# Performance work log

Measured on AMD Instinct MI355X. Metric: run time of the kernel, lower is better.

## Reference

```python
"""One inference step (DEPTH layers) of a hybrid streaming encoder trunk.

Each layer (sandwich RMSNorm around every sub-layer):
  h = x + 0.5 * post1(SwiGLU_1(pre1(x)))                 macaron half-step FFN
  n = pre_mix(h); [z_a | x_b] = n @ w_in                  one combined input projection
  a = gMLP spatial gating over 128-position chunks       (4 head groups x 128 ch)
  b = S5 diagonal complex SSM + half-GLU                  (32 groups x 16 ch, P=64)
  h = h + post_mix(concat(norm(a), norm(b)) @ w_out)      one output projection
  y = h + 0.5 * post2(SwiGLU_2(pre2(h)))                 macaron half-step FFN

Inputs:
  x_prompt (BATCH, SEQ, D_MODEL): first SEQ frames of BATCH new streams.
  x_sample (DEC_BATCH, DEC_SEQ, D_MODEL): next frames of DEC_BATCH running streams
     (positions PAST_LEN..PAST_LEN+DEC_SEQ-1; PAST_LEN is a multiple of 128).
  state_ssm_re, state_ssm_im (DEPTH, DEC_BATCH, B_GROUPS, B_STATE): carried S5 state.
  followed by the per-layer weights (leading DEPTH axis).

Returns the tuple
  (y_prompt (BATCH, SEQ, D_MODEL),
   y_sample (DEC_BATCH, DEC_SEQ, D_MODEL),
   state_ssm_re_prompt (DEPTH, BATCH, B_GROUPS, B_STATE),
   state_ssm_im_prompt (DEPTH, BATCH, B_GROUPS, B_STATE),
   state_ssm_re_sample (DEPTH, DEC_BATCH, B_GROUPS, B_STATE),
   state_ssm_im_sample (DEPTH, DEC_BATCH, B_GROUPS, B_STATE),
   state_gmlp_v_sample (DEPTH, DEC_BATCH, DEC_SEQ, A_WIDTH))
The prompt leaves no gMLP rows (SEQ ends on a 128-chunk boundary); the sample
frames open a new 128-chunk, so their normalised v rows are the new gMLP state.
"""
import math
import jax, jax.numpy as jnp
from jax import lax

D_MODEL = 1024
BATCH = 2
SEQ = 16384
DEPTH = 1
DEC_BATCH = 8
DEC_SEQ = 16

CHUNK = 64
D_FF = 2816
A_WIDTH = 512
A_HEADS = 4
A_HEAD_DIM = A_WIDTH // A_HEADS
A_CHUNK = 128
B_WIDTH = 512
B_GROUP = 16
B_GROUPS = B_WIDTH // B_GROUP
B_STATE = 64
D_MIX = A_WIDTH + B_WIDTH
D_IN = 2 * A_WIDTH + B_WIDTH
EPS = 1e-6
DT_MIN = 1e-3
DT_MAX = 1e-1


def _rmsnorm(x, g):
    xf = x.astype(jnp.float32)
    y = xf * lax.rsqrt(jnp.mean(xf * xf, axis=-1, keepdims=True) + EPS)
    return (y * g.astype(jnp.float32)).astype(x.dtype)


def _swiglu(x, w_gate, w_up, w_down):
    return (jax.nn.silu(x @ w_gate) * (x @ w_up)) @ w_down


def _gmlp_mixer(z, g_v, w_s, b_s):
    bsz, length, _ = z.shape
    z = jax.nn.gelu(z)
    u, v = jnp.split(z, 2, axis=-1)
    v = _rmsnorm(v.reshape(bsz, length, A_HEADS, A_HEAD_DIM), g_v.reshape(A_HEADS, A_HEAD_DIM))
    c = min(length, A_CHUNK)
    mask = jnp.tril(jnp.ones((c, c), dtype=bool))
    ws = jnp.where(mask, w_s[:, :c, :c], 0)
    vc = v.reshape(bsz, length // c, c, A_HEADS, A_HEAD_DIM)
    s = jnp.einsum('hts,bnshd->bnthd', ws, vc) + b_s[:, :c].T[None, None, :, :, None]
    out = u * s.reshape(bsz, length, A_WIDTH)
    return out, v.reshape(bsz, length, A_WIDTH)


def _s5_mixer(xb, s0, lam_re, lam_im, log_dt, b_re, b_im, c_re, c_im, d_skip, w_glu, b_glu):
    bsz, length, _ = xb.shape
    f32 = jnp.float32
    lam = lax.complex(lam_re.astype(f32), lam_im.astype(f32))
    dt = jnp.exp(log_dt.astype(f32))[:, None]
    lam_bar = jnp.exp(lam * dt)
    b_bar = ((lam_bar - 1.0) / lam)[:, :, None] * lax.complex(b_re.astype(f32), b_im.astype(f32))
    c_mat = lax.complex(c_re.astype(f32), c_im.astype(f32))
    u = xb.astype(f32).reshape(bsz, length, B_GROUPS, B_GROUP)
    bu = jnp.einsum('gpn,blgn->blgp', b_bar, u.astype(jnp.complex64))
    bu = bu.at[:, 0].add(lam_bar[None] * s0)
    a = jnp.broadcast_to(lam_bar, bu.shape)

    def combine(left, right):
        a_l, b_l = left
        a_r, b_r = right
        return a_l * a_r, a_r * b_l + b_r

    _, states = lax.associative_scan(combine, (a, bu), axis=1)
    y = jnp.einsum('gnp,blgp->blgn', c_mat, states).real + d_skip.astype(f32).reshape(B_GROUPS, B_GROUP) * u
    y = jax.nn.gelu(y.reshape(bsz, length, B_WIDTH))
    y = y * jax.nn.sigmoid(y @ w_glu.astype(f32) + b_glu.astype(f32))
    return y.astype(xb.dtype), states[:, -1]


def _layer(x, s0, g_ffn1_pre, w_ffn1_gate, w_ffn1_up, w_ffn1_down, g_ffn1_post,
           g_mix_pre, w_in, gmlp_g_v, gmlp_w_s, gmlp_b_s,
           s5_lam_re, s5_lam_im, s5_log_dt, s5_b_re, s5_b_im, s5_c_re, s5_c_im, s5_d,
           s5_w_glu, s5_b_glu, g_a_out, g_b_out, w_out, g_mix_post,
           g_ffn2_pre, w_ffn2_gate, w_ffn2_up, w_ffn2_down, g_ffn2_post):
    h = x + 0.5 * _rmsnorm(_swiglu(_rmsnorm(x, g_ffn1_pre), w_ffn1_gate, w_ffn1_up, w_ffn1_down), g_ffn1_post)
    proj = _rmsnorm(h, g_mix_pre) @ w_in
    a_out, v_rows = _gmlp_mixer(proj[..., :2 * A_WIDTH], gmlp_g_v, gmlp_w_s, gmlp_b_s)
    b_out, s_last = _s5_mixer(proj[..., 2 * A_WIDTH:], s0, s5_lam_re, s5_lam_im, s5_log_dt,
                              s5_b_re, s5_b_im, s5_c_re, s5_c_im, s5_d, s5_w_glu, s5_b_glu)
    mixed = jnp.concatenate([_rmsnorm(a_out, g_a_out), _rmsnorm(b_out, g_b_out)], axis=-1) @ w_out
    h = h + _rmsnorm(mixed, g_mix_post)
    h = h + 0.5 * _rmsnorm(_swiglu(_rmsnorm(h, g_ffn2_pre), w_ffn2_gate, w_ffn2_up, w_ffn2_down), g_ffn2_post)
    return h, v_rows, s_last


def setup_inputs(seed: int = 0) -> dict:
    key = jax.random.key(seed)
    ks = iter(jax.random.split(key, 64))
    f32 = jnp.float32

    def nrm(shape, scale):
        return scale * jax.random.normal(next(ks), shape, f32)

    def gain(n):
        return 1.0 + nrm((DEPTH, n), 0.02)

    L = DEPTH
    inp = {}
    inp['x_prompt'] = nrm((BATCH, SEQ, D_MODEL), 1.0)
    inp['x_sample'] = nrm((DEC_BATCH, DEC_SEQ, D_MODEL), 1.0)
    inp['state_ssm_re'] = nrm((L, DEC_BATCH, B_GROUPS, B_STATE), 0.1)
    inp['state_ssm_im'] = nrm((L, DEC_BATCH, B_GROUPS, B_STATE), 0.1)
    inp['g_ffn1_pre'] = gain(D_MODEL)
    inp['w_ffn1_gate'] = nrm((L, D_MODEL, D_FF), D_MODEL ** -0.5)
    inp['w_ffn1_up'] = nrm((L, D_MODEL, D_FF), D_MODEL ** -0.5)
    inp['w_ffn1_down'] = nrm((L, D_FF, D_MODEL), D_FF ** -0.5)
    inp['g_ffn1_post'] = gain(D_MODEL)
    inp['g_mix_pre'] = gain(D_MODEL)
    inp['w_in'] = nrm((L, D_MODEL, D_IN), D_MODEL ** -0.5)
    inp['gmlp_g_v'] = gain(A_WIDTH)
    inp['gmlp_w_s'] = nrm((L, A_HEADS, A_CHUNK, A_CHUNK), A_CHUNK ** -0.5)
    inp['gmlp_b_s'] = 1.0 + nrm((L, A_HEADS, A_CHUNK), 0.02)
    inp['s5_lam_re'] = -0.5 + nrm((L, B_GROUPS, B_STATE), 0.01)
    inp['s5_lam_im'] = jnp.pi * jnp.arange(B_STATE, dtype=f32) + nrm((L, B_GROUPS, B_STATE), 0.01)
    inp['s5_log_dt'] = jax.random.uniform(next(ks), (L, B_GROUPS), f32, math.log(DT_MIN), math.log(DT_MAX))
    inp['s5_b_re'] = nrm((L, B_GROUPS, B_STATE, B_GROUP), (2.0 * B_GROUP) ** -0.5)
    inp['s5_b_im'] = nrm((L, B_GROUPS, B_STATE, B_GROUP), (2.0 * B_GROUP) ** -0.5)
    inp['s5_c_re'] = nrm((L, B_GROUPS, B_GROUP, B_STATE), (2.0 * B_STATE) ** -0.5)
    inp['s5_c_im'] = nrm((L, B_GROUPS, B_GROUP, B_STATE), (2.0 * B_STATE) ** -0.5)
    inp['s5_d'] = nrm((L, B_WIDTH), 1.0)
    inp['s5_w_glu'] = nrm((L, B_WIDTH, B_WIDTH), B_WIDTH ** -0.5)
    inp['s5_b_glu'] = nrm((L, B_WIDTH), 0.02)
    inp['g_a_out'] = gain(A_WIDTH)
    inp['g_b_out'] = gain(B_WIDTH)
    inp['w_out'] = nrm((L, D_MIX, D_MODEL), D_MIX ** -0.5)
    inp['g_mix_post'] = gain(D_MODEL)
    inp['g_ffn2_pre'] = gain(D_MODEL)
    inp['w_ffn2_gate'] = nrm((L, D_MODEL, D_FF), D_MODEL ** -0.5)
    inp['w_ffn2_up'] = nrm((L, D_MODEL, D_FF), D_MODEL ** -0.5)
    inp['w_ffn2_down'] = nrm((L, D_FF, D_MODEL), D_FF ** -0.5)
    inp['g_ffn2_post'] = gain(D_MODEL)
    return inp


def reference(x_prompt, x_sample, state_ssm_re, state_ssm_im,
              g_ffn1_pre, w_ffn1_gate, w_ffn1_up, w_ffn1_down, g_ffn1_post,
              g_mix_pre, w_in, gmlp_g_v, gmlp_w_s, gmlp_b_s,
              s5_lam_re, s5_lam_im, s5_log_dt, s5_b_re, s5_b_im, s5_c_re, s5_c_im, s5_d,
              s5_w_glu, s5_b_glu, g_a_out, g_b_out, w_out, g_mix_post,
              g_ffn2_pre, w_ffn2_gate, w_ffn2_up, w_ffn2_down, g_ffn2_post):
    if x_sample.shape[1] > CHUNK:
        raise ValueError('a later-chunk request holds at most CHUNK frames')
    weights = (g_ffn1_pre, w_ffn1_gate, w_ffn1_up, w_ffn1_down, g_ffn1_post,
               g_mix_pre, w_in, gmlp_g_v, gmlp_w_s, gmlp_b_s,
               s5_lam_re, s5_lam_im, s5_log_dt, s5_b_re, s5_b_im, s5_c_re, s5_c_im, s5_d,
               s5_w_glu, s5_b_glu, g_a_out, g_b_out, w_out, g_mix_post,
               g_ffn2_pre, w_ffn2_gate, w_ffn2_up, w_ffn2_down, g_ffn2_post)
    y_p, y_s = x_prompt, x_sample
    fin_p_list, fin_s_list, v_s_list = [], [], []
    for l in range(DEPTH):
        lw = [w[l] for w in weights]
        s0_p = jnp.zeros((x_prompt.shape[0], B_GROUPS, B_STATE), jnp.complex64)
        s0_s = lax.complex(state_ssm_re[l].astype(jnp.float32), state_ssm_im[l].astype(jnp.float32))
        y_p, _, fin_p = _layer(y_p, s0_p, *lw)
        y_s, v_s, fin_s = _layer(y_s, s0_s, *lw)
        fin_p_list.append(fin_p)
        fin_s_list.append(fin_s)
        v_s_list.append(v_s)
    fin_p = jnp.stack(fin_p_list)
    fin_s = jnp.stack(fin_s_list)
    sdt = state_ssm_re.dtype
    state_ssm_re_prompt = fin_p.real.astype(sdt)
    state_ssm_im_prompt = fin_p.imag.astype(sdt)
    state_ssm_re_sample = fin_s.real.astype(sdt)
    state_ssm_im_sample = fin_s.imag.astype(sdt)
    state_gmlp_v_sample = jnp.stack(v_s_list)
    return (y_p, y_s, state_ssm_re_prompt, state_ssm_im_prompt, state_ssm_re_sample, state_ssm_im_sample, state_gmlp_v_sample)
```

## Files before the change

### kernel.hip

```cpp
#include <hip/hip_runtime.h>
#include <hip/hip_cooperative_groups.h>
#include <cstdio>
#include <cstdint>
namespace cg = cooperative_groups;
__device__ __forceinline__ int fresh_tid() { int t = (int)threadIdx.x; asm volatile("" : "+v"(t)); return t; }
namespace pg8 {
#define PG8_LAS __attribute__((address_space(3)))
typedef unsigned short bf16_t;
typedef short bf16x8 __attribute__((ext_vector_type(8)));
typedef float f32x4 __attribute__((ext_vector_type(4)));
typedef unsigned u32x4 __attribute__((ext_vector_type(4)));
constexpr int BM = 256, BK = 64, HALF = 128, HTB = HALF * BK * 2  , STAGE_BYTES = 8 * HTB, NXCD = 8, WGM = 8;

__host__ __device__ __forceinline__ int lds_byte(int r, int c) { const int st = (r >> 4) * 2 + (c >> 5), rr = r & 15, cc = c & 31, ob = rr * 64 + cc * 2; return st * 1024 + (ob ^ (((ob >> 9) & 1) << 5)); }
__host__ __device__ __forceinline__ void stage_rc(int b, int& R, int& C) { const int st = b / 1024, sb = b % 1024, swz = sb ^ (((sb >> 9) & 1) << 5); R = (st >> 1) * 16 + swz / 64; C = (st & 1) * 32 + (swz % 64) / 2; }
__host__ __device__ __forceinline__ int perm32(int rho) { const int n = rho >> 4, i = rho & 15; return 8 * (i >> 2) + 4 * n + (i & 3); }

struct Unit { int pm, pn; };
struct Gemm { const bf16_t* A; const bf16_t* Bt; int M, N, K; };

struct StaticOrder {
    int nM, nN, nwg, G, c;
    __host__ __device__ void init(int M, int N, int G_, int c_) { nM = M / BM; nN = N / BM; nwg = nM * nN; G = G_; c = c_; }
    __host__ __device__ bool next(int i, Unit& u) const {
        const long L = (long)i * G + c; if (L >= nwg) return false;
        int wgid = (int)L; { const int q = nwg / NXCD, r = nwg % NXCD, xcd = wgid % NXCD, off = wgid / NXCD; wgid = (xcd < r ? xcd * (q + 1) : r * (q + 1) + (xcd - r) * q) + off; }
        const int nig = WGM * nN, gid = wgid / nig, fm = gid * WGM, gsz = (nM - fm) < WGM ? (nM - fm) : WGM;
        u.pm = fm + ((wgid % nig) % gsz); u.pn = (wgid % nig) / gsz; return true;
    }
    __device__ __forceinline__ void a_ready(const Unit&) const {}
    __device__ __forceinline__ void done(const Unit&) const {}
};

__device__ __forceinline__ unsigned cvt_pk_bf16(float lo, float hi) { unsigned r; asm volatile("v_cvt_pk_bf16_f32 %0, %1, %2" : "=v"(r) : "v"(lo), "v"(hi)); return r; }
__device__ __forceinline__ float bf_lo(unsigned w) { return __uint_as_float(w << 16); }
__device__ __forceinline__ float bf_hi(unsigned w) { return __uint_as_float(w & 0xffff0000u); }
__device__ __forceinline__ float sigmoid_f(float x) { return __builtin_amdgcn_rcpf(1.0f + __expf(-x)); }
__device__ __forceinline__ float silu_f(float x) { return x * sigmoid_f(x); }
__device__ __forceinline__ float gelu_t(float x) { const float u = 1.5957691216057308f * (x + 0.044715f * x * x * x); return x * sigmoid_f(u); }

struct EpiSwiglu {
    static constexpr bool PERM = true, AFTER_DRAIN = false;
    bf16_t* O; int ldc;
    __device__ __forceinline__ void operator()(const f32x4 (&acc)[2][2][4][2], const Unit& u, int wr, int wc, int fr, int fq) const {
        const int row0 = u.pm * BM + wr * 64 + fr; const int col0 = u.pn * HALF + wc * 32 + 8 * fq;
#pragma unroll
        for (int ai = 0; ai < 2; ++ai)
#pragma unroll
            for (int m = 0; m < 4; ++m) {
                bf16_t* rowp = O + (size_t)(row0 + ai * HALF + m * 16) * ldc + col0;
                const f32x4 g0 = acc[ai][0][m][0], g1 = acc[ai][0][m][1], u0 = acc[ai][1][m][0], u1 = acc[ai][1][m][1];
                u32x4 w;
                w.x = cvt_pk_bf16(silu_f(g0[0]) * u0[0], silu_f(g0[1]) * u0[1]); w.y = cvt_pk_bf16(silu_f(g0[2]) * u0[2], silu_f(g0[3]) * u0[3]);
                w.z = cvt_pk_bf16(silu_f(g1[0]) * u1[0], silu_f(g1[1]) * u1[1]); w.w = cvt_pk_bf16(silu_f(g1[2]) * u1[2], silu_f(g1[3]) * u1[3]);
                *(u32x4*)rowp = w;
            }
    }
};
template <int MODE> struct EpiBf16 {
    static constexpr bool PERM = true, AFTER_DRAIN = false;
    bf16_t* O; int ldc; int act_cols; const float* bias; const bf16_t* Y; int ldy;
    __device__ __forceinline__ void operator()(const f32x4 (&acc)[2][2][4][2], const Unit& u, int wr, int wc, int fr, int fq) const {
        const int row0 = u.pm * BM + wr * 64 + fr; const int col0 = u.pn * BM + wc * 32 + 8 * fq;
#pragma unroll
        for (int bj = 0; bj < 2; ++bj) {
            const int col = col0 + bj * HALF;
            f32x4 b0 = (f32x4){0.f, 0.f, 0.f, 0.f}, b1 = b0;
            if (MODE == 2) { b0 = *(const f32x4*)(bias + col); b1 = *(const f32x4*)(bias + col + 4); }
            const bool act = (MODE == 1) && (col < act_cols);
#pragma unroll
            for (int ai = 0; ai < 2; ++ai)
#pragma unroll
                for (int m = 0; m < 4; ++m) {
                    const size_t row = (size_t)(row0 + ai * HALF + m * 16);
                    f32x4 v0 = acc[ai][bj][m][0], v1 = acc[ai][bj][m][1];
                    if (MODE == 1) { if (act) {
#pragma unroll
                        for (int j = 0; j < 4; ++j) { v0[j] = gelu_t(v0[j]); v1[j] = gelu_t(v1[j]); } } }
                    if (MODE == 2) {
                        const u32x4 y = *(const u32x4*)(Y + row * ldy + col);
                        v0 = v0 + b0; v1 = v1 + b1;
                        v0[0] = bf_lo(y.x) * sigmoid_f(v0[0]); v0[1] = bf_hi(y.x) * sigmoid_f(v0[1]); v0[2] = bf_lo(y.y) * sigmoid_f(v0[2]); v0[3] = bf_hi(y.y) * sigmoid_f(v0[3]);
                        v1[0] = bf_lo(y.z) * sigmoid_f(v1[0]); v1[1] = bf_hi(y.z) * sigmoid_f(v1[1]); v1[2] = bf_lo(y.w) * sigmoid_f(v1[2]); v1[3] = bf_hi(y.w) * sigmoid_f(v1[3]);
                    }
                    u32x4 w; w.x = cvt_pk_bf16(v0[0], v0[1]); w.y = cvt_pk_bf16(v0[2], v0[3]); w.z = cvt_pk_bf16(v1[0], v1[1]); w.w = cvt_pk_bf16(v1[2], v1[3]);
                    *(u32x4*)(O + row * ldc + col) = w;
                }
        }
    }
};

struct EpiNull {
    static constexpr bool PERM = true, AFTER_DRAIN = false;
    bf16_t* O;
    __device__ __forceinline__ void operator()(const f32x4 (&acc)[2][2][4][2], const Unit& u, int wr, int wc, int fr, int fq) const {
        float s = 0.f;
#pragma unroll
        for (int ai = 0; ai < 2; ++ai)
#pragma unroll
            for (int bj = 0; bj < 2; ++bj)
#pragma unroll
                for (int m = 0; m < 4; ++m)
#pragma unroll
                    for (int n = 0; n < 2; ++n) s += (acc[ai][bj][m][n][0] + acc[ai][bj][m][n][1]) + (acc[ai][bj][m][n][2] + acc[ai][bj][m][n][3]);
        if (s == 12345.678f) O[u.pm + wr + wc + fr + fq] = 1;
    }
};
template <class Epi, class Sched, bool ALIGN_EPI = false, bool SP2 = false>
__device__ __forceinline__ void gemm_phase(PG8_LAS unsigned char* lds, const Gemm g, const Sched& S, const Epi& E) {
    const int tid = fresh_tid(), wid = __builtin_amdgcn_readfirstlane(tid >> 6), lane = tid & 63, wr = wid >> 2, wc = wid & 3, fr = lane & 15, fq = lane >> 4;
    const int K = g.K, nt = K / BK;
    unsigned voffA[2], voffB[2];
#pragma unroll
    for (int i = 0; i < 2; ++i) { int R, C; stage_rc(tid * 16 + i * 8192, R, C); const int Rb = Epi::PERM ? ((R & ~31) + perm32(R & 31)) : R;
        voffA[i] = (unsigned)(R * K + C) * 2u; voffB[i] = (unsigned)(Rb * K + C) * 2u; }
    const size_t kstep = (size_t)(BK * 2);
    const size_t hstep = (size_t)HALF * K * 2;
    const size_t tstep = 2 * hstep;
    const unsigned ldsw = (unsigned)wid * 1024u;
    const int aoff = lds_byte(wr * 64 + fr, fq * 8), boff = lds_byte(wc * 32 + fr, fq * 8);
#define PG8_SA(b, h) (((b) * 2 + (h)) * HTB)
#define PG8_SB(b, h) ((4 + (b) * 2 + (h)) * HTB)
#define PG8_STAGE(bufoff, gbase, voff) do { _Pragma("unroll") for (int _i = 0; _i < 2; ++_i) \
        __builtin_amdgcn_global_load_lds((const unsigned*)((const char*)(gbase) + (voff)[_i]), (PG8_LAS unsigned*)(lds + (bufoff) + ldsw + _i * 8192), 16, 0, 0); } while (0)
#define PG8_LDA(dst, b, h) do { _Pragma("unroll") for (int m = 0; m < 4; ++m) _Pragma("unroll") for (int k = 0; k < 2; ++k) dst[m][k] = *(const PG8_LAS bf16x8*)(lds + PG8_SA(b, h) + aoff + m * 2048 + k * 1024); } while (0)
#define PG8_LDB(dst, b, h) do { _Pragma("unroll") for (int n = 0; n < 2; ++n) _Pragma("unroll") for (int k = 0; k < 2; ++k) dst[n][k] = *(const PG8_LAS bf16x8*)(lds + PG8_SB(b, h) + boff + n * 2048 + k * 1024); } while (0)
#define PG8_MMA(ai, bj, At, Bt) do { __builtin_amdgcn_s_setprio(1); _Pragma("unroll") for (int m = 0; m < 4; ++m) _Pragma("unroll") for (int n = 0; n < 2; ++n) _Pragma("unroll") for (int k = 0; k < 2; ++k) \
        acc[ai][bj][m][n] = __builtin_amdgcn_mfma_f32_16x16x32_bf16(Bt[n][k], At[m][k], acc[ai][bj][m][n], 0, 0, 0); __builtin_amdgcn_s_setprio(0); } while (0)
#define PG8_WAIT_V(n) asm volatile("s_waitcnt vmcnt(" #n ")" ::: "memory")
#define PG8_WAIT_L(n) asm volatile("s_waitcnt lgkmcnt(" #n ")" ::: "memory")
#define PG8_BAR __builtin_amdgcn_s_barrier()
#define PG8_SCHED __builtin_amdgcn_sched_barrier(0)
    Unit cur, nxt; int ui = 0;
    if (!S.next(0, cur)) return;
    f32x4 acc[2][2][4][2];
#pragma unroll
    for (int a = 0; a < 2; ++a)
#pragma unroll
        for (int b = 0; b < 2; ++b)
#pragma unroll
            for (int m = 0; m < 4; ++m)
#pragma unroll
                for (int n = 0; n < 2; ++n) acc[a][b][m][n] = (f32x4){0.f, 0.f, 0.f, 0.f};
    bf16x8 At[4][2], B0[2][2], B1[2][2];
    const char* cA = (const char*)g.A + (size_t)cur.pm * tstep; const char* cB = (const char*)g.Bt + (size_t)cur.pn * tstep;
    S.a_ready(cur);
    if constexpr (SP2) {
        PG8_STAGE(PG8_SB(0, 0), cB, voffB); PG8_STAGE(PG8_SB(0, 1), cB + hstep, voffB); PG8_STAGE(PG8_SA(0, 0), cA, voffA); PG8_STAGE(PG8_SA(0, 1), cA + hstep, voffA);
        if (wr == 1) PG8_BAR;
        PG8_WAIT_V(2); PG8_BAR;
        PG8_STAGE(PG8_SB(1, 0), cB + kstep, voffB); PG8_STAGE(PG8_SA(1, 0), cA + kstep, voffA); PG8_STAGE(PG8_SB(1, 1), cB + hstep + kstep, voffB);
        PG8_WAIT_V(6); PG8_BAR;
    } else {
        PG8_STAGE(PG8_SB(0, 0), cB, voffB); PG8_STAGE(PG8_SA(0, 0), cA, voffA); PG8_STAGE(PG8_SB(0, 1), cB + hstep, voffB); PG8_STAGE(PG8_SA(0, 1), cA + hstep, voffA);
        if (wr == 1) PG8_BAR;
        PG8_WAIT_V(4); PG8_BAR;
        PG8_STAGE(PG8_SB(1, 0), cB + kstep, voffB); PG8_STAGE(PG8_SA(1, 0), cA + kstep, voffA); PG8_STAGE(PG8_SB(1, 1), cB + hstep + kstep, voffB);
        PG8_WAIT_V(6); PG8_BAR;
    }
    for (;;) {
        const bool has_next = S.next(ui + 1, nxt);
        const char* nA = has_next ? (const char*)g.A + (size_t)nxt.pm * tstep : cA; const char* nB = has_next ? (const char*)g.Bt + (size_t)nxt.pn * tstep : cB;
        for (int t = 0; t < nt; t += 2) {
            const bool last = (t == nt - 2);
            const char* a1 = cA + (size_t)(t + 1) * kstep;
            const char* a2 = last ? nA : cA + (size_t)(t + 2) * kstep; const char* b2 = last ? nB : cB + (size_t)(t + 2) * kstep;
            const char* a3 = a2 + kstep; const char* b3 = b2 + kstep;
            if (last && has_next) S.a_ready(nxt);
            if constexpr (SP2) {
            PG8_LDB(B0, 0, 0); PG8_LDB(B1, 0, 1); PG8_SCHED; PG8_LDA(At, 0, 0); PG8_STAGE(PG8_SA(1, 1), a1 + hstep, voffA);
            PG8_WAIT_V(8); PG8_WAIT_L(0); PG8_BAR; PG8_MMA(0, 0, At, B0); PG8_MMA(0, 1, At, B1); PG8_BAR; PG8_SCHED;
            PG8_LDA(At, 0, 1); PG8_STAGE(PG8_SB(0, 0), b2, voffB); PG8_STAGE(PG8_SB(0, 1), b2 + hstep, voffB); PG8_STAGE(PG8_SA(0, 0), a2, voffA);
            PG8_WAIT_V(8); PG8_WAIT_L(0); PG8_BAR; PG8_MMA(1, 0, At, B0); PG8_MMA(1, 1, At, B1); PG8_BAR; PG8_SCHED;
            PG8_LDB(B0, 1, 0); PG8_LDB(B1, 1, 1); PG8_SCHED; PG8_LDA(At, 1, 0); PG8_STAGE(PG8_SA(0, 1), a2 + hstep, voffA);
            PG8_WAIT_V(8); PG8_WAIT_L(0); PG8_BAR; PG8_MMA(0, 0, At, B0); PG8_MMA(0, 1, At, B1); PG8_BAR; PG8_SCHED;
            PG8_LDA(At, 1, 1); PG8_STAGE(PG8_SB(1, 0), b3, voffB); PG8_STAGE(PG8_SB(1, 1), b3 + hstep, voffB); PG8_STAGE(PG8_SA(1, 0), a3, voffA);
            PG8_WAIT_V(8); PG8_WAIT_L(0); PG8_BAR; PG8_MMA(1, 0, At, B0); PG8_MMA(1, 1, At, B1); PG8_BAR; PG8_SCHED;
            } else {
            PG8_LDB(B0, 0, 0); PG8_SCHED; PG8_LDA(At, 0, 0); PG8_STAGE(PG8_SA(1, 1), a1 + hstep, voffA);
            PG8_WAIT_L(8); PG8_BAR; PG8_WAIT_L(0); PG8_MMA(0, 0, At, B0); PG8_BAR; PG8_SCHED;
            PG8_LDB(B1, 0, 1); PG8_STAGE(PG8_SB(0, 0), b2, voffB);
            PG8_BAR; PG8_WAIT_L(0); PG8_MMA(0, 1, At, B1); PG8_BAR;
            PG8_LDA(At, 0, 1); PG8_STAGE(PG8_SA(0, 0), a2, voffA);
            PG8_BAR; PG8_WAIT_L(0); PG8_MMA(1, 0, At, B0); PG8_BAR; PG8_SCHED;
            PG8_STAGE(PG8_SB(0, 1), b2 + hstep, voffB);
            PG8_WAIT_V(6); PG8_BAR; PG8_MMA(1, 1, At, B1); PG8_BAR;
            PG8_LDB(B0, 1, 0); PG8_SCHED; PG8_LDA(At, 1, 0); PG8_STAGE(PG8_SA(0, 1), a2 + hstep, voffA);
            PG8_WAIT_L(8); PG8_BAR; PG8_WAIT_L(0); PG8_MMA(0, 0, At, B0); PG8_BAR; PG8_SCHED;
            PG8_LDB(B1, 1, 1); PG8_STAGE(PG8_SB(1, 0), b3, voffB);
            PG8_BAR; PG8_WAIT_L(0); PG8_MMA(0, 1, At, B1); PG8_BAR;
            PG8_LDA(At, 1, 1); PG8_STAGE(PG8_SA(1, 0), a3, voffA);
            PG8_BAR; PG8_WAIT_L(0); PG8_MMA(1, 0, At, B0); PG8_BAR; PG8_SCHED;
            PG8_STAGE(PG8_SB(1, 1), b3 + hstep, voffB);
            PG8_WAIT_V(6); PG8_BAR; PG8_MMA(1, 1, At, B1); PG8_BAR;
            }
        }
        if constexpr (ALIGN_EPI) { if (wr == 0) PG8_BAR; }
        if constexpr (!Epi::AFTER_DRAIN) { E(acc, cur, wr, wc, fr, fq); S.done(cur); }
        if (!has_next) break;
#pragma unroll
        for (int a = 0; a < 2; ++a)
#pragma unroll
            for (int b = 0; b < 2; ++b)
#pragma unroll
                for (int m = 0; m < 4; ++m)
#pragma unroll
                    for (int n = 0; n < 2; ++n) acc[a][b][m][n] = (f32x4){0.f, 0.f, 0.f, 0.f};
        cur = nxt; cA = nA; cB = nB; ++ui;
        if constexpr (ALIGN_EPI) { if (wr == 1) PG8_BAR; }
    }
    PG8_WAIT_V(0);
    if constexpr (!ALIGN_EPI) { if (wr == 0) PG8_BAR; }
    PG8_BAR;
    if constexpr (Epi::AFTER_DRAIN) { E.fused(acc, cur, wr, wc, fr, fq, lds, wid, lane); S.done(cur); }
#undef PG8_SA
#undef PG8_SB
#undef PG8_STAGE
#undef PG8_LDA
#undef PG8_LDB
#undef PG8_MMA
#undef PG8_WAIT_V
#undef PG8_WAIT_L
#undef PG8_BAR
#undef PG8_SCHED
}
}

constexpr int DM = 1024, SEQ = 16384, NBATCH = 2, MPROMPT = NBATCH * SEQ, DEC_B = 8, DEC_S = 16;
constexpr int M = MPROMPT + DEC_B * DEC_S;
constexpr int MPAD = 33024;
constexpr int DFF = 2816, DIN = 1536, AW = 512, BWD = 512, NG = 32, NP = 64, GN = 16;
constexpr int NTILE = M / 128;
constexpr float EPS = 1e-6f;
constexpr int NWAVES = 8, NTHREADS = 512;
constexpr int RR = 4;

constexpr size_t MiB = 1u << 20;
constexpr size_t WS_WGU1 = 1 * MiB, WS_WD1 = 12 * MiB, WS_WIN = 18 * MiB, WS_WGLU = 21 * MiB, WS_WOUT = 22 * MiB, WS_WGU2 = 24 * MiB, WS_WD2 = 35 * MiB;
constexpr size_t WS_WEFF = 41 * MiB, WS_BB = 42 * MiB, WS_CM = 42 * MiB + 131072, WS_LAM = 42 * MiB + 262144, WS_RS = 42 * MiB + 524288, WS_E = 43 * MiB;
constexpr size_t WS_XN = 48 * MiB, WS_D = 113 * MiB, WS_H = 178 * MiB, WS_Z = 178 * MiB, WS_YB = 275 * MiB, WS_MIX = 356 * MiB, WS_CR = 421 * MiB, WS_END = 426 * MiB;
static_assert(WS_XN + (size_t)MPAD * DM * 2 <= WS_D && WS_D + (size_t)MPAD * DM * 2 <= WS_H && WS_H + (size_t)MPAD * DFF * 2 <= WS_MIX, "ws map");
static_assert(WS_Z + (size_t)MPAD * DIN * 2 <= WS_YB && WS_YB + (size_t)MPAD * BWD * 2 <= WS_H + (size_t)MPAD * DFF * 2 && WS_MIX + (size_t)MPAD * DM * 2 <= WS_CR && WS_CR + (size_t)NTILE * NG * NP * 8 <= WS_END, "ws map 2");
static_assert(WS_E + (size_t)NTILE * NG * NP * 8 <= WS_XN, "ws map 3");

constexpr size_t OFF_Y = 0, OFF_SRE_P = (size_t)M * DM, OFF_SIM_P = OFF_SRE_P + NBATCH * NG * NP, OFF_SRE_S = OFF_SIM_P + NBATCH * NG * NP,
                 OFF_SIM_S = OFF_SRE_S + DEC_B * NG * NP, OFF_V_S = OFF_SIM_S + DEC_B * NG * NP;

constexpr int GEMM_LDS = 131072;
constexpr int S5_ROW = 132;
constexpr int S5_WAVE_BYTES = 32 * S5_ROW * 4;
constexpr int VT_STRIDE = 136;
constexpr int LDS_BYTES = 147456;
static_assert(NWAVES * (S5_WAVE_BYTES + 1024) <= LDS_BYTES - 64 && 128 * VT_STRIDE * 2 + 4096 <= LDS_BYTES - 64, "lds map");

#define LAS __attribute__((address_space(3)))
typedef unsigned short bf16;
typedef float v4f __attribute__((ext_vector_type(4)));
typedef float v2f __attribute__((ext_vector_type(2)));
typedef float v16f __attribute__((ext_vector_type(16)));
typedef unsigned v4u __attribute__((ext_vector_type(4)));
typedef unsigned v2u __attribute__((ext_vector_type(2)));
typedef short bfx8 __attribute__((ext_vector_type(8)));
#define LDS_FENCE() asm volatile("s_waitcnt lgkmcnt(0)" ::: "memory")

using pg8::cvt_pk_bf16; using pg8::bf_lo; using pg8::bf_hi; using pg8::gelu_t;

__device__ __forceinline__ float wave_sum(float v) {
#pragma unroll
    for (int o = 1; o < 64; o <<= 1) v += __shfl_xor(v, o);
    return v;
}
__device__ __forceinline__ unsigned cvt_pk_nv(float lo, float hi) { unsigned r; asm("v_cvt_pk_bf16_f32 %0, %1, %2" : "=v"(r) : "v"(lo), "v"(hi)); return r; }
__device__ __forceinline__ bf16 f2bf(float f) { return (bf16)(cvt_pk_nv(f, 0.f) & 0xffffu); }


__device__ __forceinline__ double dexp(double x) {
    const double y = x * (1.0 / 256.0); double t = 1.0;
#pragma unroll
    for (int i = 12; i >= 1; --i) t = 1.0 + t * y * (1.0 / (double)i);
#pragma unroll
    for (int i = 0; i < 8; ++i) t = t * t;
    return t;
}
__device__ __forceinline__ void dsincos(double x, double& s, double& c) {
    const double twopi = 6.283185307179586476925286766559;
    const double k = rint(x * (1.0 / twopi)); const double r = x - k * twopi, r2 = r * r;
    double ts = r, tc = 1.0; s = r; c = 1.0;
#pragma unroll
    for (int i = 1; i <= 15; ++i) { tc = -tc * r2 * (1.0 / (double)((2 * i - 1) * (2 * i))); ts = -ts * r2 * (1.0 / (double)((2 * i) * (2 * i + 1))); c += tc; s += ts; }
}

typedef const float* cfp_t;
typedef __attribute__((address_space(4))) cfp_t const* kin_t;
__device__ __forceinline__ const float* karg_in(int i) {
    auto k = __builtin_amdgcn_kernarg_segment_ptr();
    asm volatile("" : "+s"(k));
    return ((kin_t)k)[i];
}
struct Ctx {
    __device__ __forceinline__ const float* in(int i) const { return karg_in(i); }
    __device__ __forceinline__ float* out() const { return (float*)karg_in(33); }
    __device__ __forceinline__ unsigned char* ws() const { return (unsigned char*)karg_in(34); }
#define WSP(name, T, off) __device__ __forceinline__ T* name() const { return (T*)(ws() + (off)); }
    WSP(Wgu1, bf16, WS_WGU1) WSP(Wd1, bf16, WS_WD1) WSP(Win, bf16, WS_WIN) WSP(Wglu, bf16, WS_WGLU) WSP(Wout, bf16, WS_WOUT) WSP(Wgu2, bf16, WS_WGU2) WSP(Wd2, bf16, WS_WD2)
    WSP(Weff, bf16, WS_WEFF) WSP(BB, bf16, WS_BB) WSP(CM, bf16, WS_CM) WSP(XN, bf16, WS_XN) WSP(D, bf16, WS_D) WSP(H, bf16, WS_H) WSP(Z, bf16, WS_Z) WSP(YB, bf16, WS_YB) WSP(MIX, bf16, WS_MIX)
    WSP(LAM, float, WS_LAM) WSP(E, float, WS_E) WSP(RS, float, WS_RS)
#undef WSP
};

__device__ __forceinline__ void p0_transpose_item(const float* W, const float* gk, int N, bf16* WT, int K, int k0, int n0, int drow0, LAS float* scr, int lane) {
    float wv[32];
#pragma unroll
    for (int i = 0; i < 32; ++i) wv[i] = W[(size_t)(k0 + 2 * i + (lane >> 5)) * N + n0 + (lane & 31)];
    if (gk) {
#pragma unroll
        for (int i = 0; i < 32; ++i) wv[i] *= gk[k0 + 2 * i + (lane >> 5)];
    }
#pragma unroll
    for (int i = 0; i < 32; ++i) scr[(2 * i + (lane >> 5)) * 33 + (lane & 31)] = wv[i];
    LDS_FENCE();
    const int c = lane & 7;
#pragma unroll
    for (int j = 0; j < 4; ++j) { const int n = (lane >> 3) + 8 * j; const LAS float* s = scr + (8 * c) * 33 + n;
        v4u o; o.x = cvt_pk_bf16(s[0 * 33], s[1 * 33]); o.y = cvt_pk_bf16(s[2 * 33], s[3 * 33]); o.z = cvt_pk_bf16(s[4 * 33], s[5 * 33]); o.w = cvt_pk_bf16(s[6 * 33], s[7 * 33]);
        *(v4u*)(WT + (size_t)(drow0 + n) * K + k0 + 8 * c) = o; }
    LDS_FENCE();
}
__device__ __forceinline__ void p0_matrix_item(const float* W, const float* gk, int K, int N, bf16* WT, int mode, int item, LAS float* scr, int lane) {
    const int nblk = N / 32, kb = item / nblk, nb = item % nblk, n0 = 32 * nb;
    const int drow0 = (mode == 0) ? n0 : (256 * (n0 / 128) + (n0 % 128) + (mode == 2 ? 128 : 0));
    p0_transpose_item(W, gk, N, WT, K, 64 * kb, n0, drow0, scr, lane);
}
__device__ __forceinline__ const float* xrow_ptr(const Ctx& C, int row) { return row < MPROMPT ? C.in(0) + (size_t)row * DM : C.in(1) + (size_t)(row - MPROMPT) * DM; }

__device__ __forceinline__ v4f ld4_f32(const float* p) { return *(const v4f*)p; }
__device__ __forceinline__ v4f ld4_bf16(const bf16* p) { const v2u w = *(const v2u*)p; return (v4f){bf_lo(w.x), bf_hi(w.x), bf_lo(w.y), bf_hi(w.y)}; }
__device__ __forceinline__ void st4_bf16(bf16* p, v4f o) { v2u w; w.x = cvt_pk_nv(o.x, o.y); w.y = cvt_pk_nv(o.z, o.w); *(v2u*)p = w; }
__device__ __forceinline__ float ssq4(v4f v) { return (v.x * v.x + v.y * v.y) + (v.z * v.z + v.w * v.w); }
template <int R>
__device__ __forceinline__ void rows_x0(const Ctx& C, int m0, int stride, int lane) {
    v4f v[R][4]; float ss[R]; int mr[R]; bool ok[R];
#pragma unroll
    for (int r = 0; r < R; ++r) { mr[r] = m0 + r * stride; ok[r] = mr[r] < M; const float* x = xrow_ptr(C, ok[r] ? mr[r] : m0);
#pragma unroll
        for (int j = 0; j < 4; ++j) v[r][j] = ld4_f32(x + 4 * lane + 256 * j); }
    bf16* XN = C.XN();
#pragma unroll
    for (int r = 0; r < R; ++r) { float s = 0.f;
#pragma unroll
        for (int j = 0; j < 4; ++j) s += ssq4(v[r][j]);
        ss[r] = s; }
#pragma unroll
    for (int r = 0; r < R; ++r) ss[r] = rsqrtf(wave_sum(ss[r]) * (1.f / DM) + EPS);
#pragma unroll
    for (int r = 0; r < R; ++r)
#pragma unroll
        for (int j = 0; j < 4; ++j) if (ok[r]) st4_bf16(XN + (size_t)mr[r] * DM + 4 * lane + 256 * j, v[r][j] * ss[r]);
}
template <int R, bool BASE_F32, bool OUT_F32>
__device__ __forceinline__ void rows_res(const Ctx& C, int m0, int stride, const float* gpost, float scale, int lane) {
    v4f d[R][4], b[R][4]; int mr[R]; bool ok[R]; float r1[R];
    const bf16* D = C.D(); bf16* XN = C.XN();
#pragma unroll
    for (int r = 0; r < R; ++r) { mr[r] = m0 + r * stride; ok[r] = mr[r] < M; const int mm = ok[r] ? mr[r] : m0;
#pragma unroll
        for (int j = 0; j < 4; ++j) d[r][j] = ld4_bf16(D + (size_t)mm * DM + 4 * lane + 256 * j);
        if (BASE_F32) { const float* x = xrow_ptr(C, mm);
#pragma unroll
            for (int j = 0; j < 4; ++j) b[r][j] = ld4_f32(x + 4 * lane + 256 * j);
        } else { const float inv = C.RS()[mm];
#pragma unroll
            for (int j = 0; j < 4; ++j) b[r][j] = ld4_bf16(XN + (size_t)mm * DM + 4 * lane + 256 * j) * inv;
        } }
#pragma unroll
    for (int r = 0; r < R; ++r) { float s = 0.f;
#pragma unroll
        for (int j = 0; j < 4; ++j) s += ssq4(d[r][j]);
        r1[r] = s; }
#pragma unroll
    for (int r = 0; r < R; ++r) r1[r] = rsqrtf(wave_sum(r1[r]) * (1.f / DM) + EPS) * scale;
#pragma unroll
    for (int j = 0; j < 4; ++j) { const v4f gp = ld4_f32(gpost + 4 * lane + 256 * j);
#pragma unroll
        for (int r = 0; r < R; ++r) d[r][j] = b[r][j] + d[r][j] * r1[r] * gp; }
    if (OUT_F32) { float* Y = C.out();
#pragma unroll
        for (int r = 0; r < R; ++r)
#pragma unroll
            for (int j = 0; j < 4; ++j) if (ok[r]) *(v4f*)(Y + (size_t)mr[r] * DM + 4 * lane + 256 * j) = d[r][j];
    } else { float* rs = C.RS(); float t[R];
#pragma unroll
        for (int r = 0; r < R; ++r) { float s = 0.f;
#pragma unroll
            for (int j = 0; j < 4; ++j) s += ssq4(d[r][j]);
            t[r] = s; }
#pragma unroll
        for (int r = 0; r < R; ++r) t[r] = wave_sum(t[r]) * (1.f / DM) + EPS;
#pragma unroll
        for (int r = 0; r < R; ++r) { const float rstd = rsqrtf(t[r]);
#pragma unroll
            for (int j = 0; j < 4; ++j) if (ok[r]) st4_bf16(XN + (size_t)mr[r] * DM + 4 * lane + 256 * j, d[r][j] * rstd);
            if (lane == 0 && ok[r]) rs[mr[r]] = sqrtf(t[r]); }
    }
}
__device__ __forceinline__ void row_norm512(bf16* row, const float* g, int lane) {
    const v4u w = *(const v4u*)(row + 8 * lane);
    float v[8] = {bf_lo(w.x), bf_hi(w.x), bf_lo(w.y), bf_hi(w.y), bf_lo(w.z), bf_hi(w.z), bf_lo(w.w), bf_hi(w.w)};
    float s = 0.f;
#pragma unroll
    for (int i = 0; i < 8; ++i) s += v[i] * v[i];
    const float r = rsqrtf(wave_sum(s) * (1.f / 512.f) + EPS);
    const v4f g0 = *(const v4f*)(g + 8 * lane), g1 = *(const v4f*)(g + 8 * lane + 4);
    v4u o; o.x = cvt_pk_bf16(v[0] * r * g0.x, v[1] * r * g0.y); o.y = cvt_pk_bf16(v[2] * r * g0.z, v[3] * r * g0.w);
    o.z = cvt_pk_bf16(v[4] * r * g1.x, v[5] * r * g1.y); o.w = cvt_pk_bf16(v[6] * r * g1.z, v[7] * r * g1.w);
    *(v4u*)(row + 8 * lane) = o;
}

__device__ __forceinline__ void p0_prologue(const Ctx& C, LAS unsigned char* lds, int wave, int lane, int tid) {
    LAS float* scr = (LAS float*)(lds + wave * 16384);
    const int gw = blockIdx.x * NWAVES + wave, NGW = gridDim.x * NWAVES;
    constexpr int I_GU = (DM / 64) * (DFF / 32), I_D = (DFF / 64) * (DM / 32), I_IN = (DM / 64) * (DIN / 32), I_GLU = (BWD / 64) * (BWD / 32), I_OUT = (DM / 64) * (DM / 32);
    constexpr int NITEMS = 4 * I_GU + 2 * I_D + I_IN + I_GLU + I_OUT;
    for (int it = gw; it < NITEMS; it += NGW) {
        int r = it;
        if (r < I_GU) { p0_matrix_item(C.in(5), C.in(4), DM, DFF, C.Wgu1(), 1, r, scr, lane); continue; } r -= I_GU;
        if (r < I_GU) { p0_matrix_item(C.in(6), C.in(4), DM, DFF, C.Wgu1(), 2, r, scr, lane); continue; } r -= I_GU;
        if (r < I_GU) { p0_matrix_item(C.in(29), C.in(28), DM, DFF, C.Wgu2(), 1, r, scr, lane); continue; } r -= I_GU;
        if (r < I_GU) { p0_matrix_item(C.in(30), C.in(28), DM, DFF, C.Wgu2(), 2, r, scr, lane); continue; } r -= I_GU;
        if (r < I_D) { p0_matrix_item(C.in(7), nullptr, DFF, DM, C.Wd1(), 0, r, scr, lane); continue; } r -= I_D;
        if (r < I_D) { p0_matrix_item(C.in(31), nullptr, DFF, DM, C.Wd2(), 0, r, scr, lane); continue; } r -= I_D;
        if (r < I_IN) { p0_matrix_item(C.in(10), C.in(9), DM, DIN, C.Win(), 0, r, scr, lane); continue; } r -= I_IN;
        if (r < I_GLU) { p0_matrix_item(C.in(22), nullptr, BWD, BWD, C.Wglu(), 0, r, scr, lane); continue; } r -= I_GLU;
        p0_matrix_item(C.in(26), nullptr, DM, DM, C.Wout(), 0, r, scr, lane);
    }
    for (int m = gw; m < M; m += 4 * NGW) rows_x0<4>(C, m, NGW, lane);
    const int gt = blockIdx.x * NTHREADS + tid, NGT = gridDim.x * NTHREADS;
    for (int idx = (tid < 8 ? blockIdx.x * 8 + tid : NG * NP); idx < NG * NP; idx += gridDim.x * 8) {
        const int g = idx / NP, p = idx % NP;
        const double lr = (double)C.in(14)[idx], li = (double)C.in(15)[idx], dt = dexp((double)C.in(16)[g]);
        double s1, c1, s8, c8; dsincos(li * dt, s1, c1); dsincos(li * dt * 128.0, s8, c8);
        const double er = dexp(lr * dt), lbr = er * c1, lbi = er * s1;
        const double e8 = dexp(lr * dt * 128.0), l8r = e8 * c8, l8i = e8 * s8;
        C.LAM()[0 * 2048 + idx] = (float)lbr; C.LAM()[1 * 2048 + idx] = (float)lbi; C.LAM()[2 * 2048 + idx] = (float)l8r; C.LAM()[3 * 2048 + idx] = (float)l8i;
        const double a = lbr - 1.0, b = lbi, den = lr * lr + li * li, cr = (a * lr + b * li) / den, ci = (b * lr - a * li) / den;
        for (int n = 0; n < GN; ++n) {
            const double br = (double)C.in(17)[(size_t)idx * GN + n], bi = (double)C.in(18)[(size_t)idx * GN + n];
            C.BB()[((size_t)g * 128 + 2 * p) * GN + n] = f2bf((float)(cr * br - ci * bi));
            C.BB()[((size_t)g * 128 + 2 * p + 1) * GN + n] = f2bf((float)(cr * bi + ci * br));
            C.CM()[((size_t)g * GN + n) * 128 + 2 * p] = f2bf(C.in(19)[((size_t)g * GN + n) * NP + p]);
            C.CM()[((size_t)g * GN + n) * 128 + 2 * p + 1] = f2bf(-C.in(20)[((size_t)g * GN + n) * NP + p]);
        }
    }
    for (int idx = gt; idx < 2 * 4 * 128 * 128; idx += NGT) {
        const int s = idx & 127, t = (idx >> 7) & 127, h = (idx >> 14) & 3, mode = idx >> 16;
        float v;
        if (mode == 0) v = (s <= t) ? C.in(12)[((size_t)h * 128 + t) * 128 + s] : 0.f;
        else v = ((s >> 4) == (t >> 4) && (s & 15) <= (t & 15)) ? C.in(12)[((size_t)h * 128 + (t & 15)) * 128 + (s & 15)] : 0.f;
        C.Weff()[idx] = f2bf(v);
    }
}

template <bool PASS2>
__device__ __forceinline__ void s5_tile(const Ctx& C, int T, int sb_lo, int sb_hi, LAS unsigned char* lds, int wave, int lane) {
    const bool sample = (T == NTILE - 1);
    const int r0 = T * 128;
    LAS float* BU = (LAS float*)(lds + wave * S5_WAVE_BYTES);
    LAS bf16* UL = (LAS bf16*)(lds + NWAVES * S5_WAVE_BYTES + wave * 1024);
    float* CR = (float*)(C.ws() + WS_CR) + ((size_t)T * NG + wave * 4) * NP * 2;
    const int tl = lane & 31, hh = lane >> 5, fr = lane & 15, kq = lane >> 4;
    const float* LAM = C.LAM();
    const bf16* Zb = C.Z() + (size_t)1024 + 64 * wave;
    if (PASS2 && !sample) {
        const int k = T & 127, tb = T - k;
        float cr[4], ci[4], l8r[4], l8i[4];
#pragma unroll
        for (int gi = 0; gi < 4; ++gi) { cr[gi] = 0.f; ci[gi] = 0.f; l8r[gi] = LAM[2 * 2048 + (wave * 4 + gi) * 64 + lane]; l8i[gi] = LAM[3 * 2048 + (wave * 4 + gi) * 64 + lane]; }
        const v2f* Ep = (const v2f*)C.E() + ((size_t)tb * NG + wave * 4) * NP + lane;
        const int nb = (k + 15) >> 4, j0 = k - 16 * nb;
        for (int jb = 0; jb < nb; ++jb) {
#pragma unroll
            for (int u = 0; u < 16; ++u) {
                const int j = j0 + 16 * jb + u; const bool ok = j >= 0; const int jc = ok ? j : 0;
#pragma unroll
                for (int gi = 0; gi < 4; ++gi) { v2f e = Ep[(size_t)jc * NG * NP + gi * NP]; if (!ok) e = (v2f){0.f, 0.f};
                    const float nr = fmaf(l8r[gi], cr[gi], fmaf(-l8i[gi], ci[gi], e.x)), ni = fmaf(l8r[gi], ci[gi], fmaf(l8i[gi], cr[gi], e.y)); cr[gi] = nr; ci[gi] = ni; }
            }
        }
#pragma unroll
        for (int gi = 0; gi < 4; ++gi) *(v2f*)(CR + (gi * 64 + lane) * 2) = (v2f){cr[gi], ci[gi]};
        asm volatile("s_waitcnt vmcnt(0)" ::: "memory");
    }
    bfx8 ac[4], q1[4], q2[4], q3[4];
#pragma unroll
    for (int sb = 0; sb < 4; ++sb) { const bf16* zp = Zb + (size_t)(r0 + 32 * sb + tl) * DIN + 8 * hh;
        ac[sb] = *(const bfx8*)(zp); q1[sb] = *(const bfx8*)(zp + 16); q2[sb] = *(const bfx8*)(zp + 32); q3[sb] = *(const bfx8*)(zp + 48); }
    for (int gi = 0; gi < 4; ++gi) {
        const int g = wave * 4 + gi;
        const float lr = LAM[0 * 2048 + g * 64 + lane], li = LAM[1 * 2048 + g * 64 + lane];
        bfx8 bb[4];
#pragma unroll
        for (int cb = 0; cb < 4; ++cb) bb[cb] = *(const bfx8*)(C.BB() + ((size_t)(g * 128 + cb * 32 + tl)) * GN + 8 * hh);
        float sr = 0.f, si = 0.f;
        bfx8 cm[4]; float dsk = 0.f;
        if (PASS2) {
#pragma unroll
            for (int ks = 0; ks < 4; ++ks) cm[ks] = *(const bfx8*)(C.CM() + ((size_t)(g * GN + fr)) * 128 + 32 * ks + 8 * kq);
            dsk = C.in(21)[16 * g + fr];
            if (!sample) { const v2f c0 = *(const v2f*)(CR + (gi * 64 + lane) * 2); sr = c0.x; si = c0.y; }
        }
#pragma unroll
        for (int sb = 0; sb < 4; ++sb) {
            if (sb < sb_lo || sb >= sb_hi) continue;
            const int rb0 = r0 + 32 * sb;
            const bfx8 a = ac[sb];
            if (PASS2) *(LAS bfx8*)(UL + tl * 16 + 8 * hh) = a;
#pragma unroll
            for (int cb = 0; cb < 4; ++cb) {
                v16f acc;
#pragma unroll
                for (int r = 0; r < 16; ++r) acc[r] = 0.f;
                acc = __builtin_amdgcn_mfma_f32_32x32x16_bf16(bb[cb], a, acc, 0, 0, 0);
#pragma unroll
                for (int rg = 0; rg < 4; ++rg) *(LAS v4f*)(BU + tl * S5_ROW + cb * 32 + 8 * rg + 4 * hh) = (v4f){acc[4 * rg], acc[4 * rg + 1], acc[4 * rg + 2], acc[4 * rg + 3]};
            }
            LDS_FENCE();
            {
                v2f bu[32];
#pragma unroll
                for (int t = 0; t < 32; ++t) bu[t] = *(const LAS v2f*)(BU + t * S5_ROW + 2 * lane);
                v2f s0a = (v2f){0.f, 0.f}, s0b = s0a;
                if (sample) { const size_t o0 = ((size_t)(2 * sb) * NG + g) * NP + lane, o1 = o0 + (size_t)NG * NP;
                    s0a = (v2f){C.in(2)[o0], C.in(3)[o0]}; s0b = (v2f){C.in(2)[o1], C.in(3)[o1]}; }
                LDS_FENCE();
#pragma unroll
                for (int t = 0; t < 32; ++t) {
                    if (sample && t == 0) { sr = s0a.x; si = s0a.y; }
                    if (sample && t == 16) { sr = s0b.x; si = s0b.y; }
                    const float nr = fmaf(lr, sr, fmaf(-li, si, bu[t].x)), ni = fmaf(lr, si, fmaf(li, sr, bu[t].y));
                    sr = nr; si = ni;
                    if (PASS2) {
                        *(LAS unsigned*)(BU + t * S5_ROW + lane) = cvt_pk_nv(sr, si);
                        if (sample && (t & 15) == 15) { const int seq = 2 * sb + (t >> 4);
                            C.out()[OFF_SRE_S + ((size_t)seq * NG + g) * NP + lane] = sr; C.out()[OFF_SIM_S + ((size_t)seq * NG + g) * NP + lane] = si; }
                    }
                }
            }
            LDS_FENCE();
            if (PASS2) {
#pragma unroll
                for (int rb = 0; rb < 2; ++rb) {
                    v4f acc = (v4f){0.f, 0.f, 0.f, 0.f};
#pragma unroll
                    for (int ks = 0; ks < 4; ++ks) {
                        const bfx8 sa = *(const LAS bfx8*)((const LAS unsigned char*)BU + (16 * rb + fr) * (S5_ROW * 4) + (32 * ks + 8 * kq) * 2);
                        acc = __builtin_amdgcn_mfma_f32_16x16x32_bf16(sa, cm[ks], acc, 0, 0, 0);
                    }
#pragma unroll
                    for (int r = 0; r < 4; ++r) {
                        LAS bf16* up = UL + (16 * rb + 4 * kq + r) * 16 + fr;
                        const float u = __uint_as_float((unsigned)(*up) << 16);
                        *up = f2bf(gelu_t(acc[r] + dsk * u));
                    }
                }
                LDS_FENCE();
                const v4u yv = *(const LAS v4u*)(UL + lane * 8);
                *(v4u*)(C.YB() + (size_t)(rb0 + (lane >> 1)) * BWD + 16 * g + 8 * (lane & 1)) = yv;
                LDS_FENCE();
            }
        }
        if (!PASS2) { v2f* Ep = (v2f*)C.E() + ((size_t)T * NG + g) * NP + lane; *Ep = (v2f){sr, si}; }
        else if (!sample && (T & 127) == 127) { const int b = T >> 7;
            C.out()[OFF_SRE_P + ((size_t)b * NG + g) * NP + lane] = sr; C.out()[OFF_SIM_P + ((size_t)b * NG + g) * NP + lane] = si; }
#pragma unroll
        for (int sb = 0; sb < 4; ++sb) { ac[sb] = q1[sb]; q1[sb] = q2[sb]; q2[sb] = q3[sb]; }
    }
}

__device__ __forceinline__ void gmlp_tile(const Ctx& C, int T, LAS unsigned char* lds, int wave, int lane, int tid) {
    const int mode = (T == NTILE - 1) ? 1 : 0;
    const int r0 = T * 128;
    LAS bf16* VT = (LAS bf16*)lds;
    LAS float* SSQ = (LAS float*)(lds + 128 * VT_STRIDE * 2);
    const int tb = wave & 3, dh = wave >> 2, tl = lane & 31, hh = lane >> 5;
    const int t = 32 * tb + tl;
    unsigned outp[4][2][8]; float ssq = 0.f;
    const bf16* zt = C.Z() + (size_t)(r0 + t) * DIN;
    const int row = tid >> 2, q = tid & 3;
    const bf16* vsrc = C.Z() + (size_t)(r0 + row) * DIN + 512 + q * 32;
    const bf16* Weff = C.Weff();
    v4u vraw[4];
#pragma unroll
    for (int i = 0; i < 4; ++i) vraw[i] = *(const v4u*)(vsrc + 8 * i);
#pragma unroll
    for (int h = 0; h < 4; ++h) {
        bfx8 wf[8];
        const bf16* wrow = Weff + ((size_t)(mode * 4 + h) * 128 + t) * 128 + 8 * hh;
#pragma unroll
        for (int ks = 0; ks < 8; ++ks) wf[ks] = *(const bfx8*)(wrow + 16 * ks);
        v2u uw[2][4];
#pragma unroll
        for (int dbi = 0; dbi < 2; ++dbi)
#pragma unroll
            for (int rg = 0; rg < 4; ++rg) uw[dbi][rg] = *(const v2u*)(zt + h * 128 + 32 * (2 * dh + dbi) + 8 * rg + 4 * hh);
        const float bias = C.in(13)[h * 128 + (mode ? (t & 15) : t)];
        __syncthreads();
        {
            float v[32]; float s = 0.f;
#pragma unroll
            for (int i = 0; i < 4; ++i) { const v4u w = vraw[i];
                v[8 * i + 0] = bf_lo(w.x); v[8 * i + 1] = bf_hi(w.x); v[8 * i + 2] = bf_lo(w.y); v[8 * i + 3] = bf_hi(w.y);
                v[8 * i + 4] = bf_lo(w.z); v[8 * i + 5] = bf_hi(w.z); v[8 * i + 6] = bf_lo(w.w); v[8 * i + 7] = bf_hi(w.w); }
            if (h < 3) {
#pragma unroll
                for (int i = 0; i < 4; ++i) vraw[i] = *(const v4u*)(vsrc + (h + 1) * 128 + 8 * i);
            }
#pragma unroll
            for (int i = 0; i < 32; ++i) s += v[i] * v[i];
            s += __shfl_xor(s, 1); s += __shfl_xor(s, 2);
            const float r = rsqrtf(s * (1.f / 128.f) + EPS);
            const float* gv = C.in(11) + h * 128 + q * 32;
#pragma unroll
            for (int i = 0; i < 32; ++i) { v[i] = v[i] * r * gv[i]; VT[(q * 32 + i) * VT_STRIDE + row] = f2bf(v[i]); }
            if (mode) { float* ov = C.out() + OFF_V_S + (size_t)row * AW + h * 128 + q * 32;
#pragma unroll
                for (int i = 0; i < 8; ++i) *(v4f*)(ov + 4 * i) = (v4f){v[4 * i], v[4 * i + 1], v[4 * i + 2], v[4 * i + 3]}; }
        }
        __syncthreads();
#pragma unroll
        for (int dbi = 0; dbi < 2; ++dbi) {
            const int db = 2 * dh + dbi;
            v16f acc;
#pragma unroll
            for (int r = 0; r < 16; ++r) acc[r] = 0.f;
#pragma unroll
            for (int ks = 0; ks < 8; ++ks) {
                const bfx8 va = *(const LAS bfx8*)(VT + (32 * db + tl) * VT_STRIDE + 16 * ks + 8 * hh);
                acc = __builtin_amdgcn_mfma_f32_32x32x16_bf16(va, wf[ks], acc, 0, 0, 0);
            }
#pragma unroll
            for (int rg = 0; rg < 4; ++rg) {
                const v2u u2 = uw[dbi][rg];
                const float o0 = bf_lo(u2.x) * (acc[4 * rg + 0] + bias), o1 = bf_hi(u2.x) * (acc[4 * rg + 1] + bias);
                const float o2 = bf_lo(u2.y) * (acc[4 * rg + 2] + bias), o3 = bf_hi(u2.y) * (acc[4 * rg + 3] + bias);
                ssq += (o0 * o0 + o1 * o1) + (o2 * o2 + o3 * o3);
                outp[h][dbi][2 * rg] = cvt_pk_bf16(o0, o1); outp[h][dbi][2 * rg + 1] = cvt_pk_bf16(o2, o3);
            }
        }
    }
    ssq += __shfl_xor(ssq, 32);
    if (hh == 0) SSQ[t * 2 + dh] = ssq;
    __syncthreads();
    const float rstd = rsqrtf((SSQ[t * 2] + SSQ[t * 2 + 1]) * (1.f / 512.f) + EPS);
    bf16* orow = C.MIX() + (size_t)(r0 + t) * DM;
    const float* gap = C.in(24);
#pragma unroll
    for (int h = 0; h < 4; ++h)
#pragma unroll
        for (int dbi = 0; dbi < 2; ++dbi)
#pragma unroll
            for (int rg = 0; rg < 4; ++rg) {
                const int c = h * 128 + 32 * (2 * dh + dbi) + 8 * rg + 4 * hh;
                const v4f ga = *(const v4f*)(gap + c);
                const unsigned w0 = outp[h][dbi][2 * rg], w1 = outp[h][dbi][2 * rg + 1];
                v2u o; o.x = cvt_pk_bf16(bf_lo(w0) * rstd * ga.x, bf_hi(w0) * rstd * ga.y); o.y = cvt_pk_bf16(bf_lo(w1) * rstd * ga.z, bf_hi(w1) * rstd * ga.w);
                *(v2u*)(orow + c) = o;
            }
    __syncthreads();
}

#define FTID const int ftid_ = fresh_tid()
#define TID (ftid_)
#define LANE (ftid_ & 63)
#define WAVE (__builtin_amdgcn_readfirstlane(ftid_ >> 6))
#define GSZ ((int)gridDim.x)
#define BX ((int)blockIdx.x)
#define GWV (BX * NWAVES + WAVE)
#define NGWV (GSZ * NWAVES)
constexpr size_t WS_CTL = 0, CTL_ZERO_BYTES = 16384;
constexpr int MISC_OFF = LDS_BYTES - 64;
#define XB_TMO      128
#define XB_XCNT(j)  (256  + 64 * (j))
#define XB_XSUB(j)  (1280 + 64 * (j))
#define XB_XGEN(j)  (2304 + 64 * (j))
#define XB_TOP      3328
#define XB_TOPGEN   3392
#define XCD_BAR_WORDS 3456
#define XB_SPIN_CAP (1u << 18)

__device__ __forceinline__ unsigned xb_ld(unsigned* p)              { return __hip_atomic_load(p, __ATOMIC_RELAXED, __HIP_MEMORY_SCOPE_AGENT); }
__device__ __forceinline__ unsigned xb_add(unsigned* p, unsigned v) { return __hip_atomic_fetch_add(p, v, __ATOMIC_RELAXED, __HIP_MEMORY_SCOPE_AGENT); }
__device__ __forceinline__ unsigned xb_xcc_id() { return (unsigned)__builtin_amdgcn_s_getreg((3 << 11) | 20) & 0xFu; }
#define XB_SPIN(cond, bar) do { unsigned _sp = 0; while (cond) { __builtin_amdgcn_s_sleep(1); \
    if ((++_sp & 255u) == 0u) { if (xb_ld(&(bar)[XB_TMO])) break; if (_sp > XB_SPIN_CAP) { atomicAdd(&(bar)[XB_TMO], 1u); break; } } } } while (0)

struct XcdBarrier {
    unsigned* bar; unsigned x;
    volatile LAS unsigned* st;
};

__device__ __forceinline__ XcdBarrier xcd_barrier_post(unsigned* bar, volatile LAS unsigned* st) {
    XcdBarrier b; b.bar = bar; b.x = xb_xcc_id(); b.st = st;
    if (threadIdx.x == 0) (void)xb_add(&bar[XB_XCNT(b.x)], 1u);
    return b;
}
__device__ __forceinline__ void xcd_barrier_complete(unsigned* bar, unsigned x, unsigned& nloc, unsigned& nx) {
    const unsigned G = gridDim.x * gridDim.y * gridDim.z;
    unsigned sum, cnt, mine, sp = 0u;
    for (;;) {
        sum = 0u; cnt = 0u; mine = 0u;
#pragma unroll
        for (unsigned j = 0; j < 16; ++j) { const unsigned c = xb_ld(&bar[XB_XCNT(j)]); sum += c; cnt += (c > 0u) ? 1u : 0u; mine = (j == x) ? c : mine; }
        if (sum == G) break;
        __builtin_amdgcn_s_sleep(1);
        if ((++sp & 255u) == 0u) { if (xb_ld(&bar[XB_TMO])) break; if (sp > XB_SPIN_CAP) { atomicAdd(&bar[XB_TMO], 1u); break; } }
    }
    nloc = mine > 0u ? mine : 1u; nx = cnt > 0u ? cnt : 1u;
}

__device__ __forceinline__ void xcd_barrier(const XcdBarrier& b) {
    asm volatile("s_waitcnt vmcnt(0)" ::: "memory");
    __syncthreads();
    if (threadIdx.x == 0) {
        unsigned* bar = b.bar;
        __builtin_amdgcn_s_waitcnt(0);
        unsigned nloc = b.st[0], nx = b.st[1];
        if (nloc == 0u) { xcd_barrier_complete(bar, b.x, nloc, nx); b.st[0] = nloc; b.st[1] = nx; }
        const unsigned old = xb_add(&bar[XB_XSUB(b.x)], 1u);
        const unsigned gen = old / nloc;
        if (old + 1u == (gen + 1u) * nloc) {
            __builtin_amdgcn_fence(__ATOMIC_RELEASE, "agent");
            asm volatile("s_waitcnt vmcnt(0)" ::: "memory");
            const unsigned og = xb_add(&bar[XB_TOP], 1u);
            const unsigned tg = og / nx;
            if (og + 1u == (tg + 1u) * nx) xb_add(&bar[XB_TOPGEN], 1u);
            else XB_SPIN(xb_ld(&bar[XB_TOPGEN]) == tg, bar);
            __builtin_amdgcn_fence(__ATOMIC_ACQUIRE, "agent");
            xb_add(&bar[XB_XGEN(b.x)], 1u);
            asm volatile("s_waitcnt vmcnt(0)" ::: "memory");
        } else {
            XB_SPIN(xb_ld(&bar[XB_XGEN(b.x)]) == gen, bar);
            __builtin_amdgcn_fence(__ATOMIC_ACQUIRE, "agent");
            asm volatile("s_waitcnt vmcnt(0)" ::: "memory");
        }
    }
    __syncthreads();
}

template <int MODE>
__device__ __forceinline__ void small_gemm(LAS unsigned char* lds, const bf16* A, const bf16* Bt, int N, int K, bf16* O, int ldc, int act_cols, const float* bias, const bf16* Yv, int ldy, const float* rs) {
    FTID; const int wave = WAVE, lane = LANE, tl = lane & 31, hh = lane >> 5;
    LAS float* red = (LAS float*)lds;
    const int nct = N / 32, nitems = 4 * nct, kw = K / 8, nks = kw / 16;
    for (int item = BX; item < nitems; item += GSZ) {
        const int rt = item & 3, ct = item >> 2;
        const int hc = 32 * ct + tl;
        const int brow = (MODE == 3) ? (256 * (hc >> 7) + (hc & 127)) : hc;
        const bf16* ap = A + (size_t)(32 * rt + tl) * K + wave * kw + 8 * hh;
        const bf16* bp = Bt + (size_t)brow * K + wave * kw + 8 * hh;
        v16f acc0, acc1;
#pragma unroll
        for (int r = 0; r < 16; ++r) { acc0[r] = 0.f; acc1[r] = 0.f; }
#pragma unroll 4
        for (int ks = 0; ks < nks; ++ks) {
            const bfx8 a = *(const bfx8*)(ap + 16 * ks);
            const bfx8 b0 = *(const bfx8*)(bp + 16 * ks);
            acc0 = __builtin_amdgcn_mfma_f32_32x32x16_bf16(b0, a, acc0, 0, 0, 0);
            if (MODE == 3) { const bfx8 b1 = *(const bfx8*)(bp + (size_t)128 * K + 16 * ks); acc1 = __builtin_amdgcn_mfma_f32_32x32x16_bf16(b1, a, acc1, 0, 0, 0); }
        }
        __syncthreads();
#pragma unroll
        for (int r = 0; r < 16; ++r) { red[(wave * 16 + r) * 64 + lane] = acc0[r]; if (MODE == 3) red[8192 + (wave * 16 + r) * 64 + lane] = acc1[r]; }
        __syncthreads();
        float v0[2], v1[2];
#pragma unroll
        for (int e = 0; e < 2; ++e) { float s0 = 0.f, s1 = 0.f;
#pragma unroll
            for (int w = 0; w < 8; ++w) { s0 += red[(w * 16 + 2 * wave + e) * 64 + lane]; if (MODE == 3) s1 += red[8192 + (w * 16 + 2 * wave + e) * 64 + lane]; }
            v0[e] = s0; v1[e] = s1; }
        const int reg = 2 * wave;
        const int col = 32 * ct + (reg & 3) + 8 * (reg >> 2) + 4 * hh;
        const size_t row = (size_t)(32 * rt + tl);
        float o0 = v0[0], o1 = v0[1];
        if (MODE == 1) { if (col < act_cols) { o0 = gelu_t(o0); o1 = gelu_t(o1); } }
        if (MODE == 2) { const unsigned y = *(const unsigned*)(Yv + row * ldy + col); o0 = bf_lo(y) * pg8::sigmoid_f(o0 + bias[col]); o1 = bf_hi(y) * pg8::sigmoid_f(o1 + bias[col + 1]); }
        if (MODE == 3) { o0 = pg8::silu_f(o0) * v1[0]; o1 = pg8::silu_f(o1) * v1[1]; }
        *(unsigned*)(O + row * ldc + col) = cvt_pk_bf16(o0, o1);
    }
    __syncthreads();
}
struct Args { const float* in[33]; float* out; unsigned char* ws; };
#ifndef PROBE
#define PROBE 0
#endif
#ifndef PH_LO
#define PH_LO 0
#endif
#ifndef PH_HI
#define PH_HI 14
#endif

__global__ void __launch_bounds__(NTHREADS, 2) fwd_kernel(Args args) {
    extern __shared__ __attribute__((aligned(16))) unsigned char lds_raw[];
    cg::grid_group grid = cg::this_grid();
    LAS unsigned char* lds = (LAS unsigned char*)lds_raw;
    Ctx C;
    if (threadIdx.x < 16) ((volatile LAS unsigned*)(lds + MISC_OFF))[threadIdx.x] = 0u;
    __syncthreads();
    (void)xcd_barrier_post((unsigned*)(C.ws() + WS_CTL), (volatile LAS unsigned*)(lds + MISC_OFF));
#define XBAR() do { XcdBarrier b_; b_.bar = (unsigned*)(C.ws() + WS_CTL); b_.x = xb_xcc_id(); b_.st = (volatile LAS unsigned*)(lds + MISC_OFF); xcd_barrier(b_); } while (0)
    { FTID; p0_prologue(C, lds, WAVE, LANE, TID); }
    grid.sync();
    { pg8::Gemm g{C.XN(), C.Wgu1(), MPROMPT, 2 * DFF, DM}; pg8::StaticOrder S; S.init(MPROMPT, 2 * DFF, GSZ, BX); pg8::EpiSwiglu E{C.H(), DFF};
      pg8::gemm_phase<pg8::EpiSwiglu, pg8::StaticOrder, true, true>(lds, g, S, E); }
    small_gemm<3>(lds, C.XN() + (size_t)MPROMPT * DM, C.Wgu1(), DFF, DM, C.H() + (size_t)MPROMPT * DFF, DFF, 0, nullptr, nullptr, 0, C.RS() + MPROMPT);
    XBAR();
    { pg8::Gemm g{C.H(), C.Wd1(), MPROMPT, DM, DFF}; pg8::StaticOrder S; S.init(MPROMPT, DM, GSZ, BX); pg8::EpiBf16<0> E{C.D(), DM, 0, nullptr, nullptr, 0};
      pg8::gemm_phase<pg8::EpiBf16<0>, pg8::StaticOrder, true, true>(lds, g, S, E); }
    small_gemm<0>(lds, C.H() + (size_t)MPROMPT * DFF, C.Wd1(), DM, DFF, C.D() + (size_t)MPROMPT * DM, DM, 0, nullptr, nullptr, 0, nullptr);
    XBAR();
    { FTID; const float* gp = C.in(8); for (int m = GWV; m < M; m += RR * NGWV) rows_res<RR, true, false>(C, m, NGWV, gp, 0.5f, LANE); }
    XBAR();
    { pg8::Gemm g{C.XN(), C.Win(), MPROMPT, DIN, DM}; pg8::StaticOrder S; S.init(MPROMPT, DIN, GSZ, BX); pg8::EpiBf16<1> E{C.Z(), DIN, 2 * AW, nullptr, nullptr, 0};
      pg8::gemm_phase<pg8::EpiBf16<1>, pg8::StaticOrder, true, true>(lds, g, S, E); }
    small_gemm<1>(lds, C.XN() + (size_t)MPROMPT * DM, C.Win(), DIN, DM, C.Z() + (size_t)MPROMPT * DIN, DIN, 2 * AW, nullptr, nullptr, 0, C.RS() + MPROMPT);
    XBAR();
    { FTID; for (int T = BX; T < NTILE - 1; T += GSZ) {
        s5_tile<false>(C, T, 0, 4, lds, WAVE, LANE);
        __syncthreads();
        gmlp_tile(C, T, lds, WAVE, LANE, TID);
    } }
    XBAR();
    { FTID; for (int T = BX; T < NTILE - 1; T += GSZ) s5_tile<true>(C, T, 0, 4, lds, WAVE, LANE);
      if (BX >= 1 && BX <= 4) s5_tile<true>(C, NTILE - 1, BX - 1, BX, lds, WAVE, LANE);
      if (BX == 0) { __syncthreads(); gmlp_tile(C, NTILE - 1, lds, WAVE, LANE, TID); } }
    XBAR();
    { pg8::Gemm g{C.YB(), C.Wglu(), MPROMPT, BWD, BWD}; pg8::StaticOrder S; S.init(MPROMPT, BWD, GSZ, BX); pg8::EpiBf16<2> E{C.MIX() + AW, DM, 0, C.in(23), C.YB(), BWD};
      pg8::gemm_phase<pg8::EpiBf16<2>, pg8::StaticOrder, true, true>(lds, g, S, E); }
    small_gemm<2>(lds, C.YB() + (size_t)MPROMPT * BWD, C.Wglu(), BWD, BWD, C.MIX() + (size_t)MPROMPT * DM + AW, DM, 0, C.in(23), C.YB() + (size_t)MPROMPT * BWD, BWD, nullptr);
    XBAR();
    { FTID; const float* gb = C.in(25); for (int m = GWV; m < M; m += NGWV) row_norm512(C.MIX() + (size_t)m * DM + AW, gb, LANE); }
    XBAR();
    { pg8::Gemm g{C.MIX(), C.Wout(), MPROMPT, DM, DM}; pg8::StaticOrder S; S.init(MPROMPT, DM, GSZ, BX); pg8::EpiBf16<0> E{C.D(), DM, 0, nullptr, nullptr, 0};
      pg8::gemm_phase<pg8::EpiBf16<0>, pg8::StaticOrder, true, true>(lds, g, S, E); }
    small_gemm<0>(lds, C.MIX() + (size_t)MPROMPT * DM, C.Wout(), DM, DM, C.D() + (size_t)MPROMPT * DM, DM, 0, nullptr, nullptr, 0, nullptr);
    XBAR();
    { FTID; const float* gp = C.in(27); for (int m = GWV; m < M; m += RR * NGWV) rows_res<RR, false, false>(C, m, NGWV, gp, 1.0f, LANE); }
    XBAR();
    { pg8::Gemm g{C.XN(), C.Wgu2(), MPROMPT, 2 * DFF, DM}; pg8::StaticOrder S; S.init(MPROMPT, 2 * DFF, GSZ, BX); pg8::EpiSwiglu E{C.H(), DFF};
      pg8::gemm_phase<pg8::EpiSwiglu, pg8::StaticOrder, true, true>(lds, g, S, E); }
    small_gemm<3>(lds, C.XN() + (size_t)MPROMPT * DM, C.Wgu2(), DFF, DM, C.H() + (size_t)MPROMPT * DFF, DFF, 0, nullptr, nullptr, 0, C.RS() + MPROMPT);
    XBAR();
    { pg8::Gemm g{C.H(), C.Wd2(), MPROMPT, DM, DFF}; pg8::StaticOrder S; S.init(MPROMPT, DM, GSZ, BX); pg8::EpiBf16<0> E{C.D(), DM, 0, nullptr, nullptr, 0};
      pg8::gemm_phase<pg8::EpiBf16<0>, pg8::StaticOrder, true, true>(lds, g, S, E); }
    small_gemm<0>(lds, C.H() + (size_t)MPROMPT * DFF, C.Wd2(), DM, DFF, C.D() + (size_t)MPROMPT * DM, DM, 0, nullptr, nullptr, 0, nullptr);
    XBAR();
    { FTID; const float* gp = C.in(32); for (int m = GWV; m < M; m += RR * NGWV) rows_res<RR, false, true>(C, m, NGWV, gp, 0.5f, LANE); }
}

extern "C" void kernel_launch(void* const* d_in, const int* in_sizes, int n_in, void* d_out, int out_size, void* d_ws, size_t ws_size, hipStream_t stream) {
    static int grid = 0;
    if (grid == 0) {
        if (n_in != 33 || ws_size < WS_END) { fprintf(stderr, "kernel_launch: unexpected n_in %d / ws %zu\n", n_in, ws_size); grid = -1; return; }
        int dev = 0, cus = 0, per_cu = 0;
        hipGetDevice(&dev);
        hipDeviceGetAttribute(&cus, hipDeviceAttributeMultiprocessorCount, dev);
        hipFuncSetAttribute((const void*)fwd_kernel, hipFuncAttributeMaxDynamicSharedMemorySize, LDS_BYTES);
        hipOccupancyMaxActiveBlocksPerMultiprocessor(&per_cu, (const void*)fwd_kernel, NTHREADS, LDS_BYTES);
        if (per_cu < 1) { fprintf(stderr, "kernel_launch: occupancy query says %d blocks per CU\n", per_cu); per_cu = 1; }
        grid = cus * per_cu;
    }
    if (grid < 0) return;
    if (hipMemsetAsync((char*)d_ws + WS_CTL, 0, CTL_ZERO_BYTES, stream) != hipSuccess) { fprintf(stderr, "memset failed\n"); return; }
    Args a{};
    for (int i = 0; i < 33; ++i) a.in[i] = (const float*)d_in[i];
    a.out = (float*)d_out; a.ws = (unsigned char*)d_ws;
    void* params[] = {&a};
    hipError_t e = hipLaunchCooperativeKernel((const void*)fwd_kernel, dim3(grid), dim3(NTHREADS), params, LDS_BYTES, stream);
    if (e != hipSuccess) fprintf(stderr, "cooperative launch failed: %s (grid %d)\n", hipGetErrorString(e), grid);
}
```

Baseline: 1.586 ms.

## Rework weight prep, S5 tile staging, gMLP stores and small-GEMM interleaving

Weight transposition now uses block-wide 64x256 tiles with coalesced float4 loads instead of per-wave 64x32 tiles. The S5 tile is restructured: carried state lives in registers, the next input rows are prefetched into LDS, and the recurrence loop is reordered. gMLP output goes through an LDS transpose so global stores are wide and coalesced. The decode-row small GEMMs are split so part runs before the big GEMM phase, which is meant to balance work across blocks, and an unused EpiSwigluP epilogue plus extra lambda powers are added. The many simultaneous changes raise correctness risk.

```diff
diff --git a/kernel.hip b/kernel.hip
--- a/kernel.hip
+++ b/kernel.hip
@@ -104,6 +104,30 @@
 #pragma unroll
                     for (int n = 0; n < 2; ++n) s += (acc[ai][bj][m][n][0] + acc[ai][bj][m][n][1]) + (acc[ai][bj][m][n][2] + acc[ai][bj][m][n][3]);
         if (s == 12345.678f) O[u.pm + wr + wc + fr + fq] = 1;
+    }
+};
+template <int P> struct EpiSwigluP {
+    static constexpr bool PERM = true, AFTER_DRAIN = false;
+    bf16_t* O; int ldc;
+    __device__ __forceinline__ void operator()(const f32x4 (&acc)[2][2][4][2], const Unit& u, int wr, int wc, int fr, int fq) const {
+        const int row0 = u.pm * BM + wr * 64 + fr; const int col0 = u.pn * HALF + wc * 32 + 8 * fq;
+#pragma unroll
+        for (int ai = 0; ai < 2; ++ai)
+#pragma unroll
+            for (int m = 0; m < 4; ++m) {
+                bf16_t* rowp = O + (size_t)(row0 + ai * HALF + m * 16) * ldc + col0;
+                const f32x4 g0 = acc[ai][0][m][0], g1 = acc[ai][0][m][1], u0 = acc[ai][1][m][0], u1 = acc[ai][1][m][1];
+                u32x4 w;
+                if (P == 1) {
+                    w.x = cvt_pk_bf16(silu_f(g0[0]) * u0[0], silu_f(g0[1]) * u0[1]); w.y = cvt_pk_bf16(silu_f(g0[2]) * u0[2], silu_f(g0[3]) * u0[3]);
+                    w.z = cvt_pk_bf16(silu_f(g1[0]) * u1[0], silu_f(g1[1]) * u1[1]); w.w = cvt_pk_bf16(silu_f(g1[2]) * u1[2], silu_f(g1[3]) * u1[3]);
+                    if ((w.x ^ w.y ^ w.z ^ w.w) == 0x12345678u) *(u32x4*)rowp = w;
+                } else {
+                    w.x = cvt_pk_bf16(g0[0] + u0[0], g0[1] + u0[1]); w.y = cvt_pk_bf16(g0[2] + u0[2], g0[3] + u0[3]);
+                    w.z = cvt_pk_bf16(g1[0] + u1[0], g1[1] + u1[1]); w.w = cvt_pk_bf16(g1[2] + u1[2], g1[3] + u1[3]);
+                    *(u32x4*)rowp = w;
+                }
+            }
     }
 };
 template <class Epi, class Sched, bool ALIGN_EPI = false, bool SP2 = false>
@@ -237,11 +261,11 @@
 
 constexpr size_t MiB = 1u << 20;
 constexpr size_t WS_WGU1 = 1 * MiB, WS_WD1 = 12 * MiB, WS_WIN = 18 * MiB, WS_WGLU = 21 * MiB, WS_WOUT = 22 * MiB, WS_WGU2 = 24 * MiB, WS_WD2 = 35 * MiB;
-constexpr size_t WS_WEFF = 41 * MiB, WS_BB = 42 * MiB, WS_CM = 42 * MiB + 131072, WS_LAM = 42 * MiB + 262144, WS_RS = 42 * MiB + 524288, WS_E = 43 * MiB;
+constexpr size_t WS_WEFF = 41 * MiB, WS_BB = 42 * MiB, WS_CM = 42 * MiB + 131072, WS_LAM = 42 * MiB + 262144, WS_RS = 42 * MiB + 524288, WS_E = 43 * MiB, WS_BB4 = 47 * MiB + 524288;
 constexpr size_t WS_XN = 48 * MiB, WS_D = 113 * MiB, WS_H = 178 * MiB, WS_Z = 178 * MiB, WS_YB = 275 * MiB, WS_MIX = 356 * MiB, WS_CR = 421 * MiB, WS_END = 426 * MiB;
 static_assert(WS_XN + (size_t)MPAD * DM * 2 <= WS_D && WS_D + (size_t)MPAD * DM * 2 <= WS_H && WS_H + (size_t)MPAD * DFF * 2 <= WS_MIX, "ws map");
 static_assert(WS_Z + (size_t)MPAD * DIN * 2 <= WS_YB && WS_YB + (size_t)MPAD * BWD * 2 <= WS_H + (size_t)MPAD * DFF * 2 && WS_MIX + (size_t)MPAD * DM * 2 <= WS_CR && WS_CR + (size_t)NTILE * NG * NP * 8 <= WS_END, "ws map 2");
-static_assert(WS_E + (size_t)NTILE * NG * NP * 8 <= WS_XN, "ws map 3");
+static_assert(WS_E + (size_t)NTILE * NG * NP * 8 <= WS_BB4 && WS_BB4 + (size_t)NG * 128 * 64 * 2 <= WS_XN, "ws map 3");
 
 constexpr size_t OFF_Y = 0, OFF_SRE_P = (size_t)M * DM, OFF_SIM_P = OFF_SRE_P + NBATCH * NG * NP, OFF_SRE_S = OFF_SIM_P + NBATCH * NG * NP,
                  OFF_SIM_S = OFF_SRE_S + DEC_B * NG * NP, OFF_V_S = OFF_SIM_S + DEC_B * NG * NP;
@@ -249,9 +273,10 @@
 constexpr int GEMM_LDS = 131072;
 constexpr int S5_ROW = 132;
 constexpr int S5_WAVE_BYTES = 32 * S5_ROW * 4;
+constexpr int OT_STRIDE = 520;
 constexpr int VT_STRIDE = 136;
 constexpr int LDS_BYTES = 147456;
-static_assert(NWAVES * (S5_WAVE_BYTES + 1024) <= LDS_BYTES - 64 && 128 * VT_STRIDE * 2 + 4096 <= LDS_BYTES - 64, "lds map");
+static_assert(128 * VT_STRIDE * 2 + 4096 <= LDS_BYTES - 64 && 128 * OT_STRIDE * 2 <= LDS_BYTES - 64, "lds map");
 
 #define LAS __attribute__((address_space(3)))
 typedef unsigned short bf16;
@@ -270,6 +295,8 @@
     for (int o = 1; o < 64; o <<= 1) v += __shfl_xor(v, o);
     return v;
 }
+typedef __bf16 bf16x2_t __attribute__((ext_vector_type(2)));
+__device__ __forceinline__ unsigned cvt_pk_c(float lo, float hi) { const v2f v = {lo, hi}; const bf16x2_t b = __builtin_convertvector(v, bf16x2_t); return __builtin_bit_cast(unsigned, b); }
 __device__ __forceinline__ unsigned cvt_pk_nv(float lo, float hi) { unsigned r; asm("v_cvt_pk_bf16_f32 %0, %1, %2" : "=v"(r) : "v"(lo), "v"(hi)); return r; }
 __device__ __forceinline__ bf16 f2bf(float f) { return (bf16)(cvt_pk_nv(f, 0.f) & 0xffffu); }
 
@@ -304,32 +331,33 @@
 #define WSP(name, T, off) __device__ __forceinline__ T* name() const { return (T*)(ws() + (off)); }
     WSP(Wgu1, bf16, WS_WGU1) WSP(Wd1, bf16, WS_WD1) WSP(Win, bf16, WS_WIN) WSP(Wglu, bf16, WS_WGLU) WSP(Wout, bf16, WS_WOUT) WSP(Wgu2, bf16, WS_WGU2) WSP(Wd2, bf16, WS_WD2)
     WSP(Weff, bf16, WS_WEFF) WSP(BB, bf16, WS_BB) WSP(CM, bf16, WS_CM) WSP(XN, bf16, WS_XN) WSP(D, bf16, WS_D) WSP(H, bf16, WS_H) WSP(Z, bf16, WS_Z) WSP(YB, bf16, WS_YB) WSP(MIX, bf16, WS_MIX)
-    WSP(LAM, float, WS_LAM) WSP(E, float, WS_E) WSP(RS, float, WS_RS)
+    WSP(BB4, bf16, WS_BB4) WSP(LAM, float, WS_LAM) WSP(E, float, WS_E) WSP(RS, float, WS_RS)
 #undef WSP
 };
 
-__device__ __forceinline__ void p0_transpose_item(const float* W, const float* gk, int N, bf16* WT, int K, int k0, int n0, int drow0, LAS float* scr, int lane) {
-    float wv[32];
-#pragma unroll
-    for (int i = 0; i < 32; ++i) wv[i] = W[(size_t)(k0 + 2 * i + (lane >> 5)) * N + n0 + (lane & 31)];
+__device__ __forceinline__ void p0_block_item(const float* W, const float* gk, int K, int N, bf16* WT, int mode, int item, LAS float* tile, int tid) {
+    const int nblk = N / 256, kb = item / nblk, nb = item % nblk, k0 = 64 * kb, n0 = 256 * nb;
+    const int lr = tid >> 6, lc = 4 * (tid & 63);
+    v4f v[8];
+#pragma unroll
+    for (int i = 0; i < 8; ++i) v[i] = *(const v4f*)(W + (size_t)(k0 + lr + 8 * i) * N + n0 + lc);
     if (gk) {
 #pragma unroll
-        for (int i = 0; i < 32; ++i) wv[i] *= gk[k0 + 2 * i + (lane >> 5)];
-    }
-#pragma unroll
-    for (int i = 0; i < 32; ++i) scr[(2 * i + (lane >> 5)) * 33 + (lane & 31)] = wv[i];
-    LDS_FENCE();
-    const int c = lane & 7;
-#pragma unroll
-    for (int j = 0; j < 4; ++j) { const int n = (lane >> 3) + 8 * j; const LAS float* s = scr + (8 * c) * 33 + n;
-        v4u o; o.x = cvt_pk_bf16(s[0 * 33], s[1 * 33]); o.y = cvt_pk_bf16(s[2 * 33], s[3 * 33]); o.z = cvt_pk_bf16(s[4 * 33], s[5 * 33]); o.w = cvt_pk_bf16(s[6 * 33], s[7 * 33]);
-        *(v4u*)(WT + (size_t)(drow0 + n) * K + k0 + 8 * c) = o; }
-    LDS_FENCE();
-}
-__device__ __forceinline__ void p0_matrix_item(const float* W, const float* gk, int K, int N, bf16* WT, int mode, int item, LAS float* scr, int lane) {
-    const int nblk = N / 32, kb = item / nblk, nb = item % nblk, n0 = 32 * nb;
-    const int drow0 = (mode == 0) ? n0 : (256 * (n0 / 128) + (n0 % 128) + (mode == 2 ? 128 : 0));
-    p0_transpose_item(W, gk, N, WT, K, 64 * kb, n0, drow0, scr, lane);
+        for (int i = 0; i < 8; ++i) v[i] = v[i] * gk[k0 + lr + 8 * i];
+    }
+    __syncthreads();
+#pragma unroll
+    for (int i = 0; i < 8; ++i) { LAS float* p = tile + (lr + 8 * i) * 257 + lc; p[0] = v[i].x; p[1] = v[i].y; p[2] = v[i].z; p[3] = v[i].w; }
+    __syncthreads();
+    const int c = tid & 7;
+#pragma unroll
+    for (int j = 0; j < 4; ++j) {
+        const int n = (tid >> 3) + 64 * j, ng = n0 + n;
+        const int drow = (mode == 0) ? ng : (256 * (ng >> 7) + (ng & 127) + (mode == 2 ? 128 : 0));
+        const LAS float* sp = tile + (8 * c) * 257 + n;
+        v4u o; o.x = cvt_pk_nv(sp[0 * 257], sp[1 * 257]); o.y = cvt_pk_nv(sp[2 * 257], sp[3 * 257]); o.z = cvt_pk_nv(sp[4 * 257], sp[5 * 257]); o.w = cvt_pk_nv(sp[6 * 257], sp[7 * 257]);
+        *(v4u*)(WT + (size_t)drow * K + k0 + 8 * c) = o;
+    }
 }
 __device__ __forceinline__ const float* xrow_ptr(const Ctx& C, int row) { return row < MPROMPT ? C.in(0) + (size_t)row * DM : C.in(1) + (size_t)(row - MPROMPT) * DM; }
 
@@ -417,21 +445,21 @@
 }
 
 __device__ __forceinline__ void p0_prologue(const Ctx& C, LAS unsigned char* lds, int wave, int lane, int tid) {
-    LAS float* scr = (LAS float*)(lds + wave * 16384);
+    LAS float* tile = (LAS float*)lds;
     const int gw = blockIdx.x * NWAVES + wave, NGW = gridDim.x * NWAVES;
-    constexpr int I_GU = (DM / 64) * (DFF / 32), I_D = (DFF / 64) * (DM / 32), I_IN = (DM / 64) * (DIN / 32), I_GLU = (BWD / 64) * (BWD / 32), I_OUT = (DM / 64) * (DM / 32);
+    constexpr int I_GU = (DM / 64) * (DFF / 256), I_D = (DFF / 64) * (DM / 256), I_IN = (DM / 64) * (DIN / 256), I_GLU = (BWD / 64) * (BWD / 256), I_OUT = (DM / 64) * (DM / 256);
     constexpr int NITEMS = 4 * I_GU + 2 * I_D + I_IN + I_GLU + I_OUT;
-    for (int it = gw; it < NITEMS; it += NGW) {
+    for (int it = blockIdx.x; it < NITEMS; it += gridDim.x) {
         int r = it;
-        if (r < I_GU) { p0_matrix_item(C.in(5), C.in(4), DM, DFF, C.Wgu1(), 1, r, scr, lane); continue; } r -= I_GU;
-        if (r < I_GU) { p0_matrix_item(C.in(6), C.in(4), DM, DFF, C.Wgu1(), 2, r, scr, lane); continue; } r -= I_GU;
-        if (r < I_GU) { p0_matrix_item(C.in(29), C.in(28), DM, DFF, C.Wgu2(), 1, r, scr, lane); continue; } r -= I_GU;
-        if (r < I_GU) { p0_matrix_item(C.in(30), C.in(28), DM, DFF, C.Wgu2(), 2, r, scr, lane); continue; } r -= I_GU;
-        if (r < I_D) { p0_matrix_item(C.in(7), nullptr, DFF, DM, C.Wd1(), 0, r, scr, lane); continue; } r -= I_D;
-        if (r < I_D) { p0_matrix_item(C.in(31), nullptr, DFF, DM, C.Wd2(), 0, r, scr, lane); continue; } r -= I_D;
-        if (r < I_IN) { p0_matrix_item(C.in(10), C.in(9), DM, DIN, C.Win(), 0, r, scr, lane); continue; } r -= I_IN;
-        if (r < I_GLU) { p0_matrix_item(C.in(22), nullptr, BWD, BWD, C.Wglu(), 0, r, scr, lane); continue; } r -= I_GLU;
-        p0_matrix_item(C.in(26), nullptr, DM, DM, C.Wout(), 0, r, scr, lane);
+        if (r < I_GU) { p0_block_item(C.in(5), C.in(4), DM, DFF, C.Wgu1(), 1, r, tile, tid); continue; } r -= I_GU;
+        if (r < I_GU) { p0_block_item(C.in(6), C.in(4), DM, DFF, C.Wgu1(), 2, r, tile, tid); continue; } r -= I_GU;
+        if (r < I_GU) { p0_block_item(C.in(29), C.in(28), DM, DFF, C.Wgu2(), 1, r, tile, tid); continue; } r -= I_GU;
+        if (r < I_GU) { p0_block_item(C.in(30), C.in(28), DM, DFF, C.Wgu2(), 2, r, tile, tid); continue; } r -= I_GU;
+        if (r < I_D) { p0_block_item(C.in(7), nullptr, DFF, DM, C.Wd1(), 0, r, tile, tid); continue; } r -= I_D;
+        if (r < I_D) { p0_block_item(C.in(31), nullptr, DFF, DM, C.Wd2(), 0, r, tile, tid); continue; } r -= I_D;
+        if (r < I_IN) { p0_block_item(C.in(10), C.in(9), DM, DIN, C.Win(), 0, r, tile, tid); continue; } r -= I_IN;
+        if (r < I_GLU) { p0_block_item(C.in(22), nullptr, BWD, BWD, C.Wglu(), 0, r, tile, tid); continue; } r -= I_GLU;
+        p0_block_item(C.in(26), nullptr, DM, DM, C.Wout(), 0, r, tile, tid);
     }
     for (int m = gw; m < M; m += 4 * NGW) rows_x0<4>(C, m, NGW, lane);
     const int gt = blockIdx.x * NTHREADS + tid, NGT = gridDim.x * NTHREADS;
@@ -443,6 +471,9 @@
         const double e8 = dexp(lr * dt * 128.0), l8r = e8 * c8, l8i = e8 * s8;
         C.LAM()[0 * 2048 + idx] = (float)lbr; C.LAM()[1 * 2048 + idx] = (float)lbi; C.LAM()[2 * 2048 + idx] = (float)l8r; C.LAM()[3 * 2048 + idx] = (float)l8i;
         const double a = lbr - 1.0, b = lbi, den = lr * lr + li * li, cr = (a * lr + b * li) / den, ci = (b * lr - a * li) / den;
+        const double p2r = lbr * lbr - lbi * lbi, p2i = 2.0 * lbr * lbi, p3r = p2r * lbr - p2i * lbi, p3i = p2r * lbi + p2i * lbr, p4r = p2r * p2r - p2i * p2i, p4i = 2.0 * p2r * p2i;
+        C.LAM()[4 * 2048 + idx] = (float)p4r; C.LAM()[5 * 2048 + idx] = (float)p4i;
+        const double pwr[4] = {p3r, p2r, lbr, 1.0}, pwi[4] = {p3i, p2i, lbi, 0.0};
         for (int n = 0; n < GN; ++n) {
             const double br = (double)C.in(17)[(size_t)idx * GN + n], bi = (double)C.in(18)[(size_t)idx * GN + n];
             C.BB()[((size_t)g * 128 + 2 * p) * GN + n] = f2bf((float)(cr * br - ci * bi));
@@ -460,21 +491,28 @@
     }
 }
 
+constexpr int XU_STRIDE = 72;
+constexpr int BH_STRIDE = 136;
+constexpr int S5W_BYTES = 32 * XU_STRIDE * 2 + 32 * BH_STRIDE * 2;
+static_assert(NWAVES * S5W_BYTES <= LDS_BYTES - 64, "s5 lds");
 template <bool PASS2>
 __device__ __forceinline__ void s5_tile(const Ctx& C, int T, int sb_lo, int sb_hi, LAS unsigned char* lds, int wave, int lane) {
     const bool sample = (T == NTILE - 1);
     const int r0 = T * 128;
-    LAS float* BU = (LAS float*)(lds + wave * S5_WAVE_BYTES);
-    LAS bf16* UL = (LAS bf16*)(lds + NWAVES * S5_WAVE_BYTES + wave * 1024);
-    float* CR = (float*)(C.ws() + WS_CR) + ((size_t)T * NG + wave * 4) * NP * 2;
-    const int tl = lane & 31, hh = lane >> 5, fr = lane & 15, kq = lane >> 4;
+    LAS bf16* XU = (LAS bf16*)(lds + wave * S5W_BYTES);
+    LAS bf16* BH = XU + 32 * XU_STRIDE;
+    const int tl = lane & 31, hh = lane >> 5, fr = lane & 15, kq = lane >> 4, xrow = lane >> 3, xpart = lane & 7;
     const float* LAM = C.LAM();
     const bf16* Zb = C.Z() + (size_t)1024 + 64 * wave;
+    float sr[4], si[4], lr[4], li[4], dsk[4];
+#pragma unroll
+    for (int gi = 0; gi < 4; ++gi) { const int g = wave * 4 + gi; sr[gi] = 0.f; si[gi] = 0.f; lr[gi] = LAM[0 * 2048 + g * 64 + lane]; li[gi] = LAM[1 * 2048 + g * 64 + lane];
+        dsk[gi] = PASS2 ? C.in(21)[16 * g + fr] : 0.f; }
     if (PASS2 && !sample) {
         const int k = T & 127, tb = T - k;
-        float cr[4], ci[4], l8r[4], l8i[4];
-#pragma unroll
-        for (int gi = 0; gi < 4; ++gi) { cr[gi] = 0.f; ci[gi] = 0.f; l8r[gi] = LAM[2 * 2048 + (wave * 4 + gi) * 64 + lane]; l8i[gi] = LAM[3 * 2048 + (wave * 4 + gi) * 64 + lane]; }
+        float l8r[4], l8i[4];
+#pragma unroll
+        for (int gi = 0; gi < 4; ++gi) { l8r[gi] = LAM[2 * 2048 + (wave * 4 + gi) * 64 + lane]; l8i[gi] = LAM[3 * 2048 + (wave * 4 + gi) * 64 + lane]; }
         const v2f* Ep = (const v2f*)C.E() + ((size_t)tb * NG + wave * 4) * NP + lane;
         const int nb = (k + 15) >> 4, j0 = k - 16 * nb;
         for (int jb = 0; jb < nb; ++jb) {
@@ -483,37 +521,40 @@
                 const int j = j0 + 16 * jb + u; const bool ok = j >= 0; const int jc = ok ? j : 0;
 #pragma unroll
                 for (int gi = 0; gi < 4; ++gi) { v2f e = Ep[(size_t)jc * NG * NP + gi * NP]; if (!ok) e = (v2f){0.f, 0.f};
-                    const float nr = fmaf(l8r[gi], cr[gi], fmaf(-l8i[gi], ci[gi], e.x)), ni = fmaf(l8r[gi], ci[gi], fmaf(l8i[gi], cr[gi], e.y)); cr[gi] = nr; ci[gi] = ni; }
-            }
-        }
-#pragma unroll
-        for (int gi = 0; gi < 4; ++gi) *(v2f*)(CR + (gi * 64 + lane) * 2) = (v2f){cr[gi], ci[gi]};
-        asm volatile("s_waitcnt vmcnt(0)" ::: "memory");
-    }
-    bfx8 ac[4], q1[4], q2[4], q3[4];
-#pragma unroll
-    for (int sb = 0; sb < 4; ++sb) { const bf16* zp = Zb + (size_t)(r0 + 32 * sb + tl) * DIN + 8 * hh;
-        ac[sb] = *(const bfx8*)(zp); q1[sb] = *(const bfx8*)(zp + 16); q2[sb] = *(const bfx8*)(zp + 32); q3[sb] = *(const bfx8*)(zp + 48); }
-    for (int gi = 0; gi < 4; ++gi) {
-        const int g = wave * 4 + gi;
-        const float lr = LAM[0 * 2048 + g * 64 + lane], li = LAM[1 * 2048 + g * 64 + lane];
-        bfx8 bb[4];
-#pragma unroll
-        for (int cb = 0; cb < 4; ++cb) bb[cb] = *(const bfx8*)(C.BB() + ((size_t)(g * 128 + cb * 32 + tl)) * GN + 8 * hh);
-        float sr = 0.f, si = 0.f;
-        bfx8 cm[4]; float dsk = 0.f;
-        if (PASS2) {
-#pragma unroll
-            for (int ks = 0; ks < 4; ++ks) cm[ks] = *(const bfx8*)(C.CM() + ((size_t)(g * GN + fr)) * 128 + 32 * ks + 8 * kq);
-            dsk = C.in(21)[16 * g + fr];
-            if (!sample) { const v2f c0 = *(const v2f*)(CR + (gi * 64 + lane) * 2); sr = c0.x; si = c0.y; }
-        }
-#pragma unroll
-        for (int sb = 0; sb < 4; ++sb) {
-            if (sb < sb_lo || sb >= sb_hi) continue;
-            const int rb0 = r0 + 32 * sb;
-            const bfx8 a = ac[sb];
-            if (PASS2) *(LAS bfx8*)(UL + tl * 16 + 8 * hh) = a;
+                    const float nr = fmaf(l8r[gi], sr[gi], fmaf(-l8i[gi], si[gi], e.x)), ni = fmaf(l8r[gi], si[gi], fmaf(l8i[gi], sr[gi], e.y)); sr[gi] = nr; si[gi] = ni; }
+            }
+        }
+    }
+    v4u xn[4];
+    {
+        const int sb0 = sb_lo;
+#pragma unroll
+        for (int i = 0; i < 4; ++i) xn[i] = *(const v4u*)(Zb + (size_t)(r0 + 32 * sb0 + xrow + 8 * i) * DIN + 8 * xpart);
+    }
+    for (int sb = sb_lo; sb < sb_hi; ++sb) {
+        const int rb0 = r0 + 32 * sb;
+#pragma unroll
+        for (int i = 0; i < 4; ++i) *(LAS v4u*)(XU + (xrow + 8 * i) * XU_STRIDE + 8 * xpart) = xn[i];
+        if (sb + 1 < sb_hi) {
+#pragma unroll
+            for (int i = 0; i < 4; ++i) xn[i] = *(const v4u*)(Zb + (size_t)(rb0 + 32 + xrow + 8 * i) * DIN + 8 * xpart);
+        }
+        LDS_FENCE();
+#pragma unroll
+        for (int gi = 0; gi < 4; ++gi) {
+            const int g = wave * 4 + gi;
+            bfx8 bb[4];
+#pragma unroll
+            for (int cb = 0; cb < 4; ++cb) bb[cb] = *(const bfx8*)(C.BB() + ((size_t)(g * 128 + cb * 32 + tl)) * GN + 8 * hh);
+            bfx8 cm[4];
+            if (PASS2) {
+#pragma unroll
+                for (int ks = 0; ks < 4; ++ks) cm[ks] = *(const bfx8*)(C.CM() + ((size_t)(g * GN + fr)) * 128 + 32 * ks + 8 * kq);
+            }
+            float s0ar = 0.f, s0ai = 0.f, s0br = 0.f, s0bi = 0.f;
+            if (sample) { const size_t o0 = ((size_t)(2 * sb) * NG + g) * NP + lane, o1 = o0 + (size_t)NG * NP;
+                s0ar = C.in(2)[o0]; s0ai = C.in(3)[o0]; s0br = C.in(2)[o1]; s0bi = C.in(3)[o1]; }
+            const bfx8 a = *(const LAS bfx8*)(XU + tl * XU_STRIDE + 16 * gi + 8 * hh);
 #pragma unroll
             for (int cb = 0; cb < 4; ++cb) {
                 v16f acc;
@@ -521,29 +562,29 @@
                 for (int r = 0; r < 16; ++r) acc[r] = 0.f;
                 acc = __builtin_amdgcn_mfma_f32_32x32x16_bf16(bb[cb], a, acc, 0, 0, 0);
 #pragma unroll
-                for (int rg = 0; rg < 4; ++rg) *(LAS v4f*)(BU + tl * S5_ROW + cb * 32 + 8 * rg + 4 * hh) = (v4f){acc[4 * rg], acc[4 * rg + 1], acc[4 * rg + 2], acc[4 * rg + 3]};
+                for (int rg = 0; rg < 4; ++rg) { v2u w; w.x = cvt_pk_c(acc[4 * rg], acc[4 * rg + 1]); w.y = cvt_pk_c(acc[4 * rg + 2], acc[4 * rg + 3]);
+                    *(LAS v2u*)(BH + tl * BH_STRIDE + cb * 32 + 8 * rg + 4 * hh) = w; }
             }
             LDS_FENCE();
             {
-                v2f bu[32];
-#pragma unroll
-                for (int t = 0; t < 32; ++t) bu[t] = *(const LAS v2f*)(BU + t * S5_ROW + 2 * lane);
-                v2f s0a = (v2f){0.f, 0.f}, s0b = s0a;
-                if (sample) { const size_t o0 = ((size_t)(2 * sb) * NG + g) * NP + lane, o1 = o0 + (size_t)NG * NP;
-                    s0a = (v2f){C.in(2)[o0], C.in(3)[o0]}; s0b = (v2f){C.in(2)[o1], C.in(3)[o1]}; }
+                unsigned bu[32];
+#pragma unroll
+                for (int t = 0; t < 32; ++t) bu[t] = *(const LAS unsigned*)(BH + t * BH_STRIDE + 2 * lane);
                 LDS_FENCE();
+                float xr = sr[gi], xi = si[gi];
 #pragma unroll
                 for (int t = 0; t < 32; ++t) {
-                    if (sample && t == 0) { sr = s0a.x; si = s0a.y; }
-                    if (sample && t == 16) { sr = s0b.x; si = s0b.y; }
-                    const float nr = fmaf(lr, sr, fmaf(-li, si, bu[t].x)), ni = fmaf(lr, si, fmaf(li, sr, bu[t].y));
-                    sr = nr; si = ni;
+                    if (sample && t == 0) { xr = s0ar; xi = s0ai; }
+                    if (sample && t == 16) { xr = s0br; xi = s0bi; }
+                    const float nr = fmaf(lr[gi], xr, fmaf(-li[gi], xi, bf_lo(bu[t]))), ni = fmaf(lr[gi], xi, fmaf(li[gi], xr, bf_hi(bu[t])));
+                    xr = nr; xi = ni;
                     if (PASS2) {
-                        *(LAS unsigned*)(BU + t * S5_ROW + lane) = cvt_pk_nv(sr, si);
+                        *(LAS unsigned*)(BH + t * BH_STRIDE + 2 * lane) = cvt_pk_nv(xr, xi);
                         if (sample && (t & 15) == 15) { const int seq = 2 * sb + (t >> 4);
-                            C.out()[OFF_SRE_S + ((size_t)seq * NG + g) * NP + lane] = sr; C.out()[OFF_SIM_S + ((size_t)seq * NG + g) * NP + lane] = si; }
+                            C.out()[OFF_SRE_S + ((size_t)seq * NG + g) * NP + lane] = xr; C.out()[OFF_SIM_S + ((size_t)seq * NG + g) * NP + lane] = xi; }
                     }
                 }
+                sr[gi] = xr; si[gi] = xi;
             }
             LDS_FENCE();
             if (PASS2) {
@@ -552,27 +593,31 @@
                     v4f acc = (v4f){0.f, 0.f, 0.f, 0.f};
 #pragma unroll
                     for (int ks = 0; ks < 4; ++ks) {
-                        const bfx8 sa = *(const LAS bfx8*)((const LAS unsigned char*)BU + (16 * rb + fr) * (S5_ROW * 4) + (32 * ks + 8 * kq) * 2);
+                        const bfx8 sa = *(const LAS bfx8*)(BH + (16 * rb + fr) * BH_STRIDE + 32 * ks + 8 * kq);
                         acc = __builtin_amdgcn_mfma_f32_16x16x32_bf16(sa, cm[ks], acc, 0, 0, 0);
                     }
 #pragma unroll
                     for (int r = 0; r < 4; ++r) {
-                        LAS bf16* up = UL + (16 * rb + 4 * kq + r) * 16 + fr;
+                        LAS bf16* up = XU + (16 * rb + 4 * kq + r) * XU_STRIDE + 16 * gi + fr;
                         const float u = __uint_as_float((unsigned)(*up) << 16);
-                        *up = f2bf(gelu_t(acc[r] + dsk * u));
+                        *up = f2bf(gelu_t(acc[r] + dsk[gi] * u));
                     }
                 }
                 LDS_FENCE();
-                const v4u yv = *(const LAS v4u*)(UL + lane * 8);
-                *(v4u*)(C.YB() + (size_t)(rb0 + (lane >> 1)) * BWD + 16 * g + 8 * (lane & 1)) = yv;
-                LDS_FENCE();
-            }
-        }
-        if (!PASS2) { v2f* Ep = (v2f*)C.E() + ((size_t)T * NG + g) * NP + lane; *Ep = (v2f){sr, si}; }
+            }
+        }
+        if (PASS2) {
+#pragma unroll
+            for (int i = 0; i < 4; ++i) *(v4u*)(C.YB() + (size_t)(rb0 + xrow + 8 * i) * BWD + 64 * wave + 8 * xpart) = *(const LAS v4u*)(XU + (xrow + 8 * i) * XU_STRIDE + 8 * xpart);
+            LDS_FENCE();
+        }
+    }
+#pragma unroll
+    for (int gi = 0; gi < 4; ++gi) {
+        const int g = wave * 4 + gi;
+        if (!PASS2) { v2f* Ep = (v2f*)C.E() + ((size_t)T * NG + g) * NP + lane; *Ep = (v2f){sr[gi], si[gi]}; }
         else if (!sample && (T & 127) == 127) { const int b = T >> 7;
-            C.out()[OFF_SRE_P + ((size_t)b * NG + g) * NP + lane] = sr; C.out()[OFF_SIM_P + ((size_t)b * NG + g) * NP + lane] = si; }
-#pragma unroll
-        for (int sb = 0; sb < 4; ++sb) { ac[sb] = q1[sb]; q1[sb] = q2[sb]; q2[sb] = q3[sb]; }
+            C.out()[OFF_SRE_P + ((size_t)b * NG + g) * NP + lane] = sr[gi]; C.out()[OFF_SIM_P + ((size_t)b * NG + g) * NP + lane] = si[gi]; }
     }
 }
 
@@ -643,7 +688,7 @@
                 const float o0 = bf_lo(u2.x) * (acc[4 * rg + 0] + bias), o1 = bf_hi(u2.x) * (acc[4 * rg + 1] + bias);
                 const float o2 = bf_lo(u2.y) * (acc[4 * rg + 2] + bias), o3 = bf_hi(u2.y) * (acc[4 * rg + 3] + bias);
                 ssq += (o0 * o0 + o1 * o1) + (o2 * o2 + o3 * o3);
-                outp[h][dbi][2 * rg] = cvt_pk_bf16(o0, o1); outp[h][dbi][2 * rg + 1] = cvt_pk_bf16(o2, o3);
+                outp[h][dbi][2 * rg] = cvt_pk_nv(o0, o1); outp[h][dbi][2 * rg + 1] = cvt_pk_nv(o2, o3);
             }
         }
     }
@@ -651,8 +696,9 @@
     if (hh == 0) SSQ[t * 2 + dh] = ssq;
     __syncthreads();
     const float rstd = rsqrtf((SSQ[t * 2] + SSQ[t * 2 + 1]) * (1.f / 512.f) + EPS);
-    bf16* orow = C.MIX() + (size_t)(r0 + t) * DM;
     const float* gap = C.in(24);
+    LAS bf16* OT = (LAS bf16*)lds;
+    __syncthreads();
 #pragma unroll
     for (int h = 0; h < 4; ++h)
 #pragma unroll
@@ -662,9 +708,15 @@
                 const int c = h * 128 + 32 * (2 * dh + dbi) + 8 * rg + 4 * hh;
                 const v4f ga = *(const v4f*)(gap + c);
                 const unsigned w0 = outp[h][dbi][2 * rg], w1 = outp[h][dbi][2 * rg + 1];
-                v2u o; o.x = cvt_pk_bf16(bf_lo(w0) * rstd * ga.x, bf_hi(w0) * rstd * ga.y); o.y = cvt_pk_bf16(bf_lo(w1) * rstd * ga.z, bf_hi(w1) * rstd * ga.w);
-                *(v2u*)(orow + c) = o;
-            }
+                v2u o; o.x = cvt_pk_nv(bf_lo(w0) * rstd * ga.x, bf_hi(w0) * rstd * ga.y); o.y = cvt_pk_nv(bf_lo(w1) * rstd * ga.z, bf_hi(w1) * rstd * ga.w);
+                *(LAS v2u*)(OT + t * OT_STRIDE + c) = o;
+            }
+    __syncthreads();
+    {
+        bf16* obase = C.MIX() + (size_t)r0 * DM;
+#pragma unroll 4
+        for (int i = 0; i < 16; ++i) { const int row = wave * 16 + i; *(v4u*)(obase + (size_t)row * DM + 8 * lane) = *(const LAS v4u*)(OT + row * OT_STRIDE + 8 * lane); }
+    }
     __syncthreads();
 }
 
@@ -747,11 +799,12 @@
 }
 
 template <int MODE>
-__device__ __forceinline__ void small_gemm(LAS unsigned char* lds, const bf16* A, const bf16* Bt, int N, int K, bf16* O, int ldc, int act_cols, const float* bias, const bf16* Yv, int ldy, const float* rs) {
+__device__ __forceinline__ void small_gemm(LAS unsigned char* lds, const bf16* A, const bf16* Bt, int N, int K, bf16* O, int ldc, int act_cols, const float* bias, const bf16* Yv, int ldy, int it0, int it1) {
     FTID; const int wave = WAVE, lane = LANE, tl = lane & 31, hh = lane >> 5;
     LAS float* red = (LAS float*)lds;
     const int nct = N / 32, nitems = 4 * nct, kw = K / 8, nks = kw / 16;
-    for (int item = BX; item < nitems; item += GSZ) {
+    for (int it = it0; it < it1; ++it) {
+        const int item = BX + it * GSZ; if (item >= nitems) break;
         const int rt = item & 3, ct = item >> 2;
         const int hc = 32 * ct + tl;
         const int brow = (MODE == 3) ? (256 * (hc >> 7) + (hc & 127)) : hc;
@@ -808,21 +861,28 @@
     __syncthreads();
     (void)xcd_barrier_post((unsigned*)(C.ws() + WS_CTL), (volatile LAS unsigned*)(lds + MISC_OFF));
 #define XBAR() do { XcdBarrier b_; b_.bar = (unsigned*)(C.ws() + WS_CTL); b_.x = xb_xcc_id(); b_.st = (volatile LAS unsigned*)(lds + MISC_OFF); xcd_barrier(b_); } while (0)
+    grid.sync();
     { FTID; p0_prologue(C, lds, WAVE, LANE, TID); }
-    grid.sync();
+    XBAR();
+    { const int stg = (BX >> 3) & 3;
+    small_gemm<3>(lds, C.XN() + (size_t)MPROMPT * DM, C.Wgu1(), DFF, DM, C.H() + (size_t)MPROMPT * DFF, DFF, 0, nullptr, nullptr, 0, 0, stg);
     { pg8::Gemm g{C.XN(), C.Wgu1(), MPROMPT, 2 * DFF, DM}; pg8::StaticOrder S; S.init(MPROMPT, 2 * DFF, GSZ, BX); pg8::EpiSwiglu E{C.H(), DFF};
       pg8::gemm_phase<pg8::EpiSwiglu, pg8::StaticOrder, true, true>(lds, g, S, E); }
-    small_gemm<3>(lds, C.XN() + (size_t)MPROMPT * DM, C.Wgu1(), DFF, DM, C.H() + (size_t)MPROMPT * DFF, DFF, 0, nullptr, nullptr, 0, C.RS() + MPROMPT);
-    XBAR();
+    small_gemm<3>(lds, C.XN() + (size_t)MPROMPT * DM, C.Wgu1(), DFF, DM, C.H() + (size_t)MPROMPT * DFF, DFF, 0, nullptr, nullptr, 0, stg, 4); }
+    XBAR();
+    { const int stg = (BX >> 3) & 3;
+    small_gemm<0>(lds, C.H() + (size_t)MPROMPT * DFF, C.Wd1(), DM, DFF, C.D() + (size_t)MPROMPT * DM, DM, 0, nullptr, nullptr, 0, 0, stg);
     { pg8::Gemm g{C.H(), C.Wd1(), MPROMPT, DM, DFF}; pg8::StaticOrder S; S.init(MPROMPT, DM, GSZ, BX); pg8::EpiBf16<0> E{C.D(), DM, 0, nullptr, nullptr, 0};
       pg8::gemm_phase<pg8::EpiBf16<0>, pg8::StaticOrder, true, true>(lds, g, S, E); }
-    small_gemm<0>(lds, C.H() + (size_t)MPROMPT * DFF, C.Wd1(), DM, DFF, C.D() + (size_t)MPROMPT * DM, DM, 0, nullptr, nullptr, 0, nullptr);
+    small_gemm<0>(lds, C.H() + (size_t)MPROMPT * DFF, C.Wd1(), DM, DFF, C.D() + (size_t)MPROMPT * DM, DM, 0, nullptr, nullptr, 0, stg, 4); }
     XBAR();
     { FTID; const float* gp = C.in(8); for (int m = GWV; m < M; m += RR * NGWV) rows_res<RR, true, false>(C, m, NGWV, gp, 0.5f, LANE); }
     XBAR();
+    { const int stg = (BX >> 3) & 3;
+    small_gemm<1>(lds, C.XN() + (size_t)MPROMPT * DM, C.Win(), DIN, DM, C.Z() + (size_t)MPROMPT * DIN, DIN, 2 * AW, nullptr, nullptr, 0, 0, stg);
     { pg8::Gemm g{C.XN(), C.Win(), MPROMPT, DIN, DM}; pg8::StaticOrder S; S.init(MPROMPT, DIN, GSZ, BX); pg8::EpiBf16<1> E{C.Z(), DIN, 2 * AW, nullptr, nullptr, 0};
       pg8::gemm_phase<pg8::EpiBf16<1>, pg8::StaticOrder, true, true>(lds, g, S, E); }
-    small_gemm<1>(lds, C.XN() + (size_t)MPROMPT * DM, C.Win(), DIN, DM, C.Z() + (size_t)MPROMPT * DIN, DIN, 2 * AW, nullptr, nullptr, 0, C.RS() + MPROMPT);
+    small_gemm<1>(lds, C.XN() + (size_t)MPROMPT * DM, C.Win(), DIN, DM, C.Z() + (size_t)MPROMPT * DIN, DIN, 2 * AW, nullptr, nullptr, 0, stg, 4); }
     XBAR();
     { FTID; for (int T = BX; T < NTILE - 1; T += GSZ) {
         s5_tile<false>(C, T, 0, 4, lds, WAVE, LANE);
@@ -834,25 +894,33 @@
       if (BX >= 1 && BX <= 4) s5_tile<true>(C, NTILE - 1, BX - 1, BX, lds, WAVE, LANE);
       if (BX == 0) { __syncthreads(); gmlp_tile(C, NTILE - 1, lds, WAVE, LANE, TID); } }
     XBAR();
+    { const int stg = (BX >> 3) & 3;
+    small_gemm<2>(lds, C.YB() + (size_t)MPROMPT * BWD, C.Wglu(), BWD, BWD, C.MIX() + (size_t)MPROMPT * DM + AW, DM, 0, C.in(23), C.YB() + (size_t)MPROMPT * BWD, BWD, 0, stg);
     { pg8::Gemm g{C.YB(), C.Wglu(), MPROMPT, BWD, BWD}; pg8::StaticOrder S; S.init(MPROMPT, BWD, GSZ, BX); pg8::EpiBf16<2> E{C.MIX() + AW, DM, 0, C.in(23), C.YB(), BWD};
       pg8::gemm_phase<pg8::EpiBf16<2>, pg8::StaticOrder, true, true>(lds, g, S, E); }
-    small_gemm<2>(lds, C.YB() + (size_t)MPROMPT * BWD, C.Wglu(), BWD, BWD, C.MIX() + (size_t)MPROMPT * DM + AW, DM, 0, C.in(23), C.YB() + (size_t)MPROMPT * BWD, BWD, nullptr);
+    small_gemm<2>(lds, C.YB() + (size_t)MPROMPT * BWD, C.Wglu(), BWD, BWD, C.MIX() + (size_t)MPROMPT * DM + AW, DM, 0, C.in(23), C.YB() + (size_t)MPROMPT * BWD, BWD, stg, 4); }
     XBAR();
     { FTID; const float* gb = C.in(25); for (int m = GWV; m < M; m += NGWV) row_norm512(C.MIX() + (size_t)m * DM + AW, gb, LANE); }
     XBAR();
+    { const int stg = (BX >> 3) & 3;
+    small_gemm<0>(lds, C.MIX() + (size_t)MPROMPT * DM, C.Wout(), DM, DM, C.D() + (size_t)MPROMPT * DM, DM, 0, nullptr, nullptr, 0, 0, stg);
     { pg8::Gemm g{C.MIX(), C.Wout(), MPROMPT, DM, DM}; pg8::StaticOrder S; S.init(MPROMPT, DM, GSZ, BX); pg8::EpiBf16<0> E{C.D(), DM, 0, nullptr, nullptr, 0};
       pg8::gemm_phase<pg8::EpiBf16<0>, pg8::StaticOrder, true, true>(lds, g, S, E); }
-    small_gemm<0>(lds, C.MIX() + (size_t)MPROMPT * DM, C.Wout(), DM, DM, C.D() + (size_t)MPROMPT * DM, DM, 0, nullptr, nullptr, 0, nullptr);
+    small_gemm<0>(lds, C.MIX() + (size_t)MPROMPT * DM, C.Wout(), DM, DM, C.D() + (size_t)MPROMPT * DM, DM, 0, nullptr, nullptr, 0, stg, 4); }
     XBAR();
     { FTID; const float* gp = C.in(27); for (int m = GWV; m < M; m += RR * NGWV) rows_res<RR, false, false>(C, m, NGWV, gp, 1.0f, LANE); }
     XBAR();
+    { const int stg = (BX >> 3) & 3;
+    small_gemm<3>(lds, C.XN() + (size_t)MPROMPT * DM, C.Wgu2(), DFF, DM, C.H() + (size_t)MPROMPT * DFF, DFF, 0, nullptr, nullptr, 0, 0, stg);
     { pg8::Gemm g{C.XN(), C.Wgu2(), MPROMPT, 2 * DFF, DM}; pg8::StaticOrder S; S.init(MPROMPT, 2 * DFF, GSZ, BX); pg8::EpiSwiglu E{C.H(), DFF};
       pg8::gemm_phase<pg8::EpiSwiglu, pg8::StaticOrder, true, true>(lds, g, S, E); }
-    small_gemm<3>(lds, C.XN() + (size_t)MPROMPT * DM, C.Wgu2(), DFF, DM, C.H() + (size_t)MPROMPT * DFF, DFF, 0, nullptr, nullptr, 0, C.RS() + MPROMPT);
-    XBAR();
+    small_gemm<3>(lds, C.XN() + (size_t)MPROMPT * DM, C.Wgu2(), DFF, DM, C.H() + (size_t)MPROMPT * DFF, DFF, 0, nullptr, nullptr, 0, stg, 4); }
+    XBAR();
+    { const int stg = (BX >> 3) & 3;
+    small_gemm<0>(lds, C.H() + (size_t)MPROMPT * DFF, C.Wd2(), DM, DFF, C.D() + (size_t)MPROMPT * DM, DM, 0, nullptr, nullptr, 0, 0, stg);
     { pg8::Gemm g{C.H(), C.Wd2(), MPROMPT, DM, DFF}; pg8::StaticOrder S; S.init(MPROMPT, DM, GSZ, BX); pg8::EpiBf16<0> E{C.D(), DM, 0, nullptr, nullptr, 0};
       pg8::gemm_phase<pg8::EpiBf16<0>, pg8::StaticOrder, true, true>(lds, g, S, E); }
-    small_gemm<0>(lds, C.H() + (size_t)MPROMPT * DFF, C.Wd2(), DM, DFF, C.D() + (size_t)MPROMPT * DM, DM, 0, nullptr, nullptr, 0, nullptr);
+    small_gemm<0>(lds, C.H() + (size_t)MPROMPT * DFF, C.Wd2(), DM, DFF, C.D() + (size_t)MPROMPT * DM, DM, 0, nullptr, nullptr, 0, stg, 4); }
     XBAR();
     { FTID; const float* gp = C.in(32); for (int m = GWV; m < M; m += RR * NGWV) rows_res<RR, false, true>(C, m, NGWV, gp, 0.5f, LANE); }
 }
```

New measurement: 1.548 ms. 1.02x faster.
